# Optimization experiments

Measured on AMD Instinct MI355X. Metric: run time of the kernel, lower is better.

The kernel has to match this reference:

```python
import jax, jax.numpy as jnp
from jax import lax
import numpy as np


D_MODEL = 2048
BATCH = 4
SEQ = 2048
DEPTH = 4

GRID_W = 64
CTX_LEN = 256
F32 = jnp.float32

N_BRANCH = 4
RMS_EPS = 1e-6
CONV_DIM = 512
CONV_WIDTH = 31
LN_EPS = 1e-5
SSD_HEADS = 12
SSD_HEAD_DIM = 64
SSD_DIM = SSD_HEADS * SSD_HEAD_DIM
SSD_GROUPS = 4
SSD_STATE = 128
SSD_CONV = 5
SSD_CHUNK = 128
SSD_XBC = SSD_DIM + 2 * SSD_GROUPS * SSD_STATE
SSD_IN = SSD_DIM + SSD_XBC + 2 * SSD_HEADS
FOURIER_GROUPS = 4
FOURIER_GROUP_DIM = 128
FOURIER_DIM = FOURIER_GROUPS * FOURIER_GROUP_DIM
RWKV_HEADS = 8
RWKV_HEAD_DIM = 64
RWKV_DIM = RWKV_HEADS * RWKV_HEAD_DIM
DECAY_LORA = 64
ICL_LORA = 64
GATE_LORA = 128
GN_EPS = 64e-5
RWKV_IN = 3 * RWKV_DIM + 2 * DECAY_LORA + ICL_LORA + GATE_LORA
RWKV_OFFSETS = [RWKV_DIM, 2 * RWKV_DIM, 3 * RWKV_DIM, 3 * RWKV_DIM + DECAY_LORA, 3 * RWKV_DIM + 2 * DECAY_LORA, 3 * RWKV_DIM + 2 * DECAY_LORA + ICL_LORA]
REC_IN = SSD_IN + RWKV_IN
IN_OFFSETS = [SSD_IN, REC_IN, REC_IN + 2 * CONV_DIM, REC_IN + 2 * CONV_DIM + FOURIER_DIM]
IN_DIM = REC_IN + 2 * CONV_DIM + FOURIER_DIM + N_BRANCH * D_MODEL
D_FF = 4 * D_MODEL


def rms_norm(v, g):
    vf = v.astype(F32)
    y = vf * lax.rsqrt(jnp.mean(vf * vf, axis=-1, keepdims=True) + RMS_EPS)
    return (y * g.astype(F32)).astype(v.dtype)


def layer_norm(v, g, b, eps):
    vf = v.astype(F32)
    mu = jnp.mean(vf, axis=-1, keepdims=True)
    var = jnp.mean(jnp.square(vf - mu), axis=-1, keepdims=True)
    return ((vf - mu) * lax.rsqrt(var + eps) * g.astype(F32) + b.astype(F32)).astype(v.dtype)


def _flip(t):
    return jnp.flip(t, axis=1)


def dwconv1d(v, w, bias):
    k, ch = w.shape
    y = lax.conv_general_dilated(v, w.astype(v.dtype)[:, None, :], (1,), [((k - 1) // 2, k // 2)],
                                 dimension_numbers=('NWC', 'WIO', 'NWC'), feature_group_count=ch)
    return y + bias.astype(v.dtype)


def token_shift(v):
    z = jnp.zeros_like(v[:, :1])
    prev = jnp.concatenate([z, v[:, :-1]], axis=1)
    nxt = jnp.concatenate([v[:, 1:], z], axis=1)
    return 0.5 * (prev + nxt) - v


def to_cols(t, rows):
    b, l, ch = t.shape
    return t.reshape(b, rows, GRID_W, ch).transpose(0, 2, 1, 3).reshape(b, l, ch)


def to_rows(t, rows):
    b, l, ch = t.shape
    return t.reshape(b, GRID_W, rows, ch).transpose(0, 2, 1, 3).reshape(b, l, ch)


def segsum(a):
    t = a.shape[-1]
    cs = jnp.cumsum(a, axis=-1)
    diff = cs[..., :, None] - cs[..., None, :]
    return jnp.where(jnp.tril(jnp.ones((t, t), dtype=bool)), diff, -jnp.inf)


def ssd_scan(xs, dt, A, Bm, Cm, h0, need_y):
    b, l, nh, p = xs.shape
    g, n = Bm.shape[2], Bm.shape[3]
    r = nh // g
    c, q = l // SSD_CHUNK, SSD_CHUNK
    xd = (xs * dt[..., None]).reshape(b, c, q, g, r, p)
    a = (dt * A).reshape(b, c, q, g, r)
    a_cs = jnp.cumsum(a, axis=2)
    Bc = Bm.reshape(b, c, q, g, n)
    decay_s = jnp.exp(a_cs[:, :, -1:] - a_cs)
    states = jnp.einsum('bcsgn,bcsgrp->bcgrpn', Bc, xd * decay_s[..., None])
    states = jnp.concatenate([h0.reshape(b, 1, g, r, p, n), states], axis=1)
    chunk_tot = jnp.pad(a_cs[:, :, -1], ((0, 0), (1, 0), (0, 0), (0, 0))).transpose(0, 2, 3, 1)
    decay_c = jnp.exp(segsum(chunk_tot))
    states = jnp.einsum('bgrzc,bcgrpn->bzgrpn', decay_c, states)
    final = states[:, -1].reshape(b, nh, p, n)
    if not need_y:
        return None, final
    Cc = Cm.reshape(b, c, q, g, n)
    L = jnp.exp(segsum(a.transpose(0, 3, 4, 1, 2)))
    CB = jnp.einsum('bclgn,bcsgn->bgcls', Cc, Bc)
    y_diag = jnp.einsum('bgrcls,bcsgrp->bclgrp', CB[:, :, None] * L, xd)
    y_off = jnp.einsum('bclgn,bcgrpn->bclgrp', Cc, states[:, :-1]) * jnp.exp(a_cs)[..., None]
    return (y_diag + y_off).reshape(b, l, nh, p), final


def ssd_branch(u, uc, ctx_out, conv_w, conv_b, A_log, dt_bias, D_skip, norm_g, w_out):
    A = -jnp.exp(A_log.astype(F32))
    dtb = dt_bias.astype(F32)
    Dsk = D_skip.astype(F32)[:, None]

    def prep(v):
        b, l, _ = v.shape
        z, xbc, dt = jnp.split(v, [SSD_DIM, SSD_DIM + SSD_XBC], axis=-1)
        xbc = jax.nn.silu(dwconv1d(xbc, conv_w, conv_b)).astype(F32)
        xs, Bm, Cm = jnp.split(xbc, [SSD_DIM, SSD_DIM + SSD_GROUPS * SSD_STATE], axis=-1)
        xs = xs.reshape(b, l, SSD_HEADS, SSD_HEAD_DIM)
        Bm = Bm.reshape(b, l, SSD_GROUPS, SSD_STATE)
        Cm = Cm.reshape(b, l, SSD_GROUPS, SSD_STATE)
        dt = jax.nn.softplus(dt.astype(F32).reshape(b, l, 2, SSD_HEADS) + dtb)
        return z, xs, Bm, Cm, dt

    def run(v, h0f, h0b, need_y):
        z, xs, Bm, Cm, dt = prep(v)
        yf, sf = ssd_scan(xs, dt[:, :, 0], A[0], Bm, Cm, h0f, need_y)
        yb, sb = ssd_scan(_flip(xs), _flip(dt[:, :, 1]), A[1], _flip(Bm), _flip(Cm), h0b, need_y)
        if not need_y:
            return None, sf, sb
        y = yf + _flip(yb) + Dsk * xs
        y = y.reshape(z.shape).astype(z.dtype) * jax.nn.silu(z)
        return rms_norm(y, norm_g) @ w_out, sf, sb

    h0 = jnp.zeros((u.shape[0], SSD_HEADS, SSD_HEAD_DIM, SSD_STATE), F32)
    yc, sf, sb = run(uc, h0, h0, ctx_out)
    y, _, _ = run(u, sf, sb, True)
    return y, yc


def rwkv7_scan(r, w, k, v, kk, ka, S0, readout):
    def step(S, inp):
        r_t, w_t, k_t, v_t, kk_t, ka_t = inp
        sa = jnp.einsum('bhvk,bhk->bhv', S, -kk_t)
        S = S * w_t[:, :, None, :] + sa[..., None] * ka_t[:, :, None, :] + v_t[..., None] * k_t[:, :, None, :]
        y = jnp.einsum('bhvk,bhk->bhv', S, r_t) if readout else None
        return S, y
    seq = tuple(jnp.moveaxis(t, 1, 0) for t in (r, w, k, v, kk, ka))
    S, ys = lax.scan(step, S0, seq)
    return (jnp.moveaxis(ys, 0, 1) if readout else None), S


def rwkv_branch(u, uc, rows, ctx_out, mu, w0, w2, a0, a2, g2, k_k, k_a, r_k, ln_g, ln_b, w_out):
    def prep(v):
        b, l, _ = v.shape
        v = v + token_shift(v) * mu
        r, k, vv, wf, wb, al, gl = jnp.split(v, RWKV_OFFSETS, axis=-1)
        heads = lambda t: t.astype(F32).reshape(b, l, RWKV_HEADS, RWKV_HEAD_DIM)

        def decay(lo, d):
            wl = -jax.nn.softplus(-(w0[d] + jnp.tanh(lo) @ w2[d])) - 0.5
            return heads(jnp.exp(-jnp.exp(wl.astype(F32))))
        a = jax.nn.sigmoid(a0 + al @ a2)
        kk = heads(k * k_k)
        kk = kk * lax.rsqrt(jnp.sum(kk * kk, axis=-1, keepdims=True) + 1e-12)
        kmod = heads(k * (1 + (a - 1) * k_a))
        g = jax.nn.sigmoid(gl) @ g2
        return heads(r), decay(wf, 0), decay(wb, 1), kmod, heads(vv), kk, kk * heads(a), g

    def run(v, S0f, S0b, need_y):
        b, l, _ = v.shape
        r, wf, wb, k, vv, kk, ka, g = prep(v)
        yf, Sf = rwkv7_scan(r, wf, k, vv, kk, ka, S0f, need_y)
        yb, Sb = rwkv7_scan(*(_flip(t) for t in (r, wb, k, vv, kk, ka)), S0b, need_y)
        if not need_y:
            return None, Sf, Sb
        y = yf + _flip(yb)
        m = jnp.mean(y, axis=-1, keepdims=True)
        var = jnp.mean(jnp.square(y - m), axis=-1, keepdims=True)
        y = ((y - m) * lax.rsqrt(var + GN_EPS)).reshape(b, l, RWKV_DIM) * ln_g + ln_b
        bonus = (jnp.sum(r * k * r_k, axis=-1, keepdims=True) * vv).reshape(b, l, RWKV_DIM)
        return ((y + bonus) * g).astype(v.dtype), Sf, Sb

    S0 = jnp.zeros((u.shape[0], RWKV_HEADS, RWKV_HEAD_DIM, RWKV_HEAD_DIM), F32)
    oc, Sf, Sb = run(uc, S0, S0, ctx_out)
    o, _, _ = run(to_cols(u, rows), Sf, Sb, True)
    y = to_rows(o, rows) @ w_out
    yc = oc @ w_out if ctx_out else None
    return y, yc


def conformer_branch(u, seg, conv_w, conv_b, ln_g, ln_b, w_out):
    b, l, _ = u.shape
    val, gate = jnp.split(u, 2, axis=-1)
    v = (val * jax.nn.sigmoid(gate)).reshape(-1, seg, CONV_DIM)
    v = dwconv1d(v, conv_w, conv_b).reshape(b, l, CONV_DIM)
    v = layer_norm(v, ln_g, ln_b, LN_EPS)
    return jax.nn.silu(v) @ w_out


def fourier_branch(u, w_out):
    b, l, _ = u.shape
    uf = u.astype(F32).reshape(b, l, FOURIER_GROUPS, FOURIER_GROUP_DIM)
    y = jnp.fft.fftn(uf, axes=(1, 3), norm='ortho').real
    return y.reshape(b, l, FOURIER_DIM).astype(u.dtype) @ w_out


def gated_merge(gate_pre, branches, w_o):
    b, l, _ = gate_pre.shape
    gates = jax.nn.sigmoid(gate_pre).reshape(b, l, N_BRANCH, D_MODEL)
    m = gates[:, :, 0] * branches[0]
    for i in range(1, N_BRANCH):
        m = m + gates[:, :, i] * branches[i]
    return m @ w_o


def hybrid_mixer(h, hc, rows, ctx_out, w_in, conv_p, ssd_p, fourier_out, rwkv_p, w_o):
    u = h @ w_in
    uc = hc @ (w_in if ctx_out else w_in[:, :REC_IN])
    u_ssd, u_rwkv, u_conv, u_fft, u_gate = jnp.split(u, IN_OFFSETS, axis=-1)
    uc_ssd, uc_rwkv = uc[..., :SSD_IN], uc[..., SSD_IN:REC_IN]
    p_ssd, pc_ssd = ssd_branch(u_ssd, uc_ssd, ctx_out, *ssd_p)
    p_rwkv, pc_rwkv = rwkv_branch(u_rwkv, uc_rwkv, rows, ctx_out, *rwkv_p)
    p_conv = conformer_branch(u_conv, GRID_W, *conv_p)
    p_fft = fourier_branch(u_fft, fourier_out)
    y = gated_merge(u_gate, (p_conv, p_ssd, p_fft, p_rwkv), w_o)
    if not ctx_out:
        return y, None
    uc_conv, uc_fft, uc_gate = uc[..., IN_OFFSETS[1]:IN_OFFSETS[2]], uc[..., IN_OFFSETS[2]:IN_OFFSETS[3]], uc[..., IN_OFFSETS[3]:]
    pc_conv = conformer_branch(uc_conv, uc_conv.shape[1], *conv_p)
    pc_fft = fourier_branch(uc_fft, fourier_out)
    yc = gated_merge(uc_gate, (pc_conv, pc_ssd, pc_fft, pc_rwkv), w_o)
    return y, yc


def sq_relu_mlp(h, w_up, w_down):
    return jnp.square(jax.nn.relu(h @ w_up)) @ w_down


def setup_inputs(seed: int = 0) -> dict:
    key = jax.random.key(seed)
    ks = iter(jax.random.split(key, 48))
    nrm = lambda shape, scale: jax.random.normal(next(ks), shape, F32) * scale
    L, D = DEPTH, D_MODEL
    x = nrm((BATCH, SEQ, D), 1.0)
    c = nrm((BATCH, D), 1.0)
    ctx = nrm((BATCH, CTX_LEN, D), 1.0)
    c_ctx = nrm((D,), 1.0)
    mod_w = nrm((L, D, 6 * D), 0.5 * D ** -0.5)
    mod_b = nrm((L, 6 * D), 0.02)
    norm_g = 1.0 + nrm((L, 4, D), 0.02)
    w_in = nrm((L, D, IN_DIM), D ** -0.5)
    conv_w = nrm((L, CONV_WIDTH, CONV_DIM), CONV_WIDTH ** -0.5)
    conv_b = nrm((L, CONV_DIM), 0.02)
    conv_ln_g = 1.0 + nrm((L, CONV_DIM), 0.02)
    conv_ln_b = nrm((L, CONV_DIM), 0.02)
    conv_out = nrm((L, CONV_DIM, D), CONV_DIM ** -0.5)
    ssd_conv_w = nrm((L, SSD_CONV, SSD_XBC), SSD_CONV ** -0.5)
    ssd_conv_b = nrm((L, SSD_XBC), 0.02)
    ssd_A_log = jnp.log(jax.random.uniform(next(ks), (L, 2, SSD_HEADS), F32, 1.0, 16.0))
    dt0 = jnp.exp(jax.random.uniform(next(ks), (L, 2, SSD_HEADS), F32, float(np.log(1e-3)), float(np.log(1e-1))))
    ssd_dt_bias = dt0 + jnp.log(-jnp.expm1(-dt0))
    ssd_D = 1.0 + nrm((L, SSD_HEADS), 0.1)
    ssd_norm_g = 1.0 + nrm((L, SSD_DIM), 0.02)
    ssd_out = nrm((L, SSD_DIM, D), SSD_DIM ** -0.5)
    fourier_out = nrm((L, FOURIER_DIM, D), FOURIER_DIM ** -0.5)
    rwkv_mu = jax.random.uniform(next(ks), (L, RWKV_IN), F32, 0.0, 1.0)
    rwkv_w0 = nrm((L, 2, RWKV_DIM), 0.5)
    rwkv_w2 = nrm((L, 2, DECAY_LORA, RWKV_DIM), 0.1 * DECAY_LORA ** -0.5)
    rwkv_a0 = nrm((L, RWKV_DIM), 0.1)
    rwkv_a2 = nrm((L, ICL_LORA, RWKV_DIM), 0.1 * ICL_LORA ** -0.5)
    rwkv_g2 = nrm((L, GATE_LORA, RWKV_DIM), GATE_LORA ** -0.5)
    rwkv_k_k = 0.85 + nrm((L, RWKV_DIM), 0.02)
    rwkv_k_a = 1.0 + nrm((L, RWKV_DIM), 0.02)
    rwkv_r_k = nrm((L, RWKV_HEADS, RWKV_HEAD_DIM), 0.1)
    rwkv_ln_g = 1.0 + nrm((L, RWKV_DIM), 0.02)
    rwkv_ln_b = nrm((L, RWKV_DIM), 0.02)
    rwkv_out = nrm((L, RWKV_DIM, D), RWKV_DIM ** -0.5)
    w_o = nrm((L, D, D), D ** -0.5)
    mlp_up = nrm((L, D, D_FF), D ** -0.5)
    mlp_down = nrm((L, D_FF, D), D_FF ** -0.5)
    return {'x': x, 'c': c, 'ctx': ctx, 'c_ctx': c_ctx, 'mod_w': mod_w, 'mod_b': mod_b,
            'norm_g': norm_g, 'w_in': w_in,
            'conv_w': conv_w, 'conv_b': conv_b, 'conv_ln_g': conv_ln_g, 'conv_ln_b': conv_ln_b, 'conv_out': conv_out,
            'ssd_conv_w': ssd_conv_w, 'ssd_conv_b': ssd_conv_b, 'ssd_A_log': ssd_A_log, 'ssd_dt_bias': ssd_dt_bias,
            'ssd_D': ssd_D, 'ssd_norm_g': ssd_norm_g, 'ssd_out': ssd_out,
            'fourier_out': fourier_out,
            'rwkv_mu': rwkv_mu, 'rwkv_w0': rwkv_w0, 'rwkv_w2': rwkv_w2, 'rwkv_a0': rwkv_a0, 'rwkv_a2': rwkv_a2,
            'rwkv_g2': rwkv_g2, 'rwkv_k_k': rwkv_k_k, 'rwkv_k_a': rwkv_k_a, 'rwkv_r_k': rwkv_r_k,
            'rwkv_ln_g': rwkv_ln_g, 'rwkv_ln_b': rwkv_ln_b, 'rwkv_out': rwkv_out,
            'w_o': w_o, 'mlp_up': mlp_up, 'mlp_down': mlp_down}


def reference(x, c, ctx, c_ctx, mod_w, mod_b, norm_g, w_in,
              conv_w, conv_b, conv_ln_g, conv_ln_b, conv_out,
              ssd_conv_w, ssd_conv_b, ssd_A_log, ssd_dt_bias, ssd_D, ssd_norm_g, ssd_out,
              fourier_out,
              rwkv_mu, rwkv_w0, rwkv_w2, rwkv_a0, rwkv_a2, rwkv_g2, rwkv_k_k, rwkv_k_a, rwkv_r_k,
              rwkv_ln_g, rwkv_ln_b, rwkv_out,
              w_o, mlp_up, mlp_down):
    rows = x.shape[1] // GRID_W
    xc = ctx
    silu_c = jax.nn.silu(c)
    silu_cc = jax.nn.silu(c_ctx)
    for i in range(DEPTH):
        last = i == DEPTH - 1
        mod = silu_c @ mod_w[i] + mod_b[i]
        modc = silu_cc @ mod_w[i] + mod_b[i]
        sh1, sc1, g1, sh2, sc2, g2 = jnp.split(mod[:, None, :], 6, axis=-1)
        csh1, csc1, cg1, csh2, csc2, cg2 = jnp.split(modc, 6, axis=-1)
        conv_p = (conv_w[i], conv_b[i], conv_ln_g[i], conv_ln_b[i], conv_out[i])
        ssd_p = (ssd_conv_w[i], ssd_conv_b[i], ssd_A_log[i], ssd_dt_bias[i], ssd_D[i], ssd_norm_g[i], ssd_out[i])
        rwkv_p = (rwkv_mu[i], rwkv_w0[i], rwkv_w2[i], rwkv_a0[i], rwkv_a2[i], rwkv_g2[i], rwkv_k_k[i],
                  rwkv_k_a[i], rwkv_r_k[i], rwkv_ln_g[i], rwkv_ln_b[i], rwkv_out[i])
        h = rms_norm(x, norm_g[i, 0]) * (1 + sc1) + sh1
        hc = rms_norm(xc, norm_g[i, 0]) * (1 + csc1) + csh1
        y, yc = hybrid_mixer(h, hc, rows, not last, w_in[i], conv_p, ssd_p, fourier_out[i], rwkv_p, w_o[i])
        x = x + g1 * rms_norm(y, norm_g[i, 1])
        h = rms_norm(x, norm_g[i, 2]) * (1 + sc2) + sh2
        x = x + g2 * rms_norm(sq_relu_mlp(h, mlp_up[i], mlp_down[i]), norm_g[i, 3])
        if not last:
            xc = xc + cg1 * rms_norm(yc, norm_g[i, 1])
            hc = rms_norm(xc, norm_g[i, 2]) * (1 + csc2) + csh2
            xc = xc + cg2 * rms_norm(sq_relu_mlp(hc, mlp_up[i], mlp_down[i]), norm_g[i, 3])
    return x
```

## Files before the change

### kernel.hip

```cpp
#include <hip/hip_runtime.h>
#include <cstdio>
#include <cstdint>
namespace pg8 {
#define PG8_LAS __attribute__((address_space(3)))
typedef unsigned short bf16_t;
typedef short bf16x8 __attribute__((ext_vector_type(8)));
typedef float f32x4 __attribute__((ext_vector_type(4)));
typedef unsigned u32x4 __attribute__((ext_vector_type(4)));
constexpr int BM = 256, BK = 64, HALF = 128, HTB = HALF * BK * 2  , STAGE_BYTES = 8 * HTB, NXCD = 8, WGM = 8;

__host__ __device__ __forceinline__ int lds_byte(int r, int c) { const int st = (r >> 4) * 2 + (c >> 5), rr = r & 15, cc = c & 31, ob = rr * 64 + cc * 2; return st * 1024 + (ob ^ (((ob >> 9) & 1) << 5)); }
__host__ __device__ __forceinline__ void stage_rc(int b, int& R, int& C) { const int st = b / 1024, sb = b % 1024, swz = sb ^ (((sb >> 9) & 1) << 5); R = (st >> 1) * 16 + swz / 64; C = (st & 1) * 32 + (swz % 64) / 2; }
__host__ __device__ __forceinline__ int perm32(int rho) { const int n = rho >> 4, i = rho & 15; return 8 * (i >> 2) + 4 * n + (i & 3); }

struct Unit { int pm, pn, kind; };
struct Gemm { const bf16_t* A; const bf16_t* Bt; int M, N, K; };

struct StaticOrder {
    int nM, nN, nwg, G, c;
    __host__ __device__ void init(int M, int N, int G_, int c_) { nM = M / BM; nN = N / BM; nwg = nM * nN; G = G_; c = c_; }
    __host__ __device__ bool next(int i, Unit& u) const {
        const long L = (long)i * G + c; if (L >= nwg) return false;
        int wgid = (int)L; { const int q = nwg / NXCD, r = nwg % NXCD, xcd = wgid % NXCD, off = wgid / NXCD; wgid = (xcd < r ? xcd * (q + 1) : r * (q + 1) + (xcd - r) * q) + off; }
        const int nig = WGM * nN, gid = wgid / nig, fm = gid * WGM, gsz = (nM - fm) < WGM ? (nM - fm) : WGM;
        u.pm = fm + ((wgid % nig) % gsz); u.pn = (wgid % nig) / gsz; return true;
    }
    __device__ __forceinline__ void a_ready(const Unit&) const {}
    __device__ __forceinline__ void done(const Unit&) const {}
};
typedef float f32x2n __attribute__((ext_vector_type(2))); typedef __bf16 bf16x2n __attribute__((ext_vector_type(2)));
__device__ __forceinline__ unsigned cvt_pk_bf16(float lo, float hi) { const bf16x2n r = __builtin_convertvector((f32x2n){lo, hi}, bf16x2n); return __builtin_bit_cast(unsigned, r); }
typedef float f32x2 __attribute__((ext_vector_type(2)));
template <class Epi, class Sched, bool ALIGN_EPI = false, bool SP2 = false>
__device__ __forceinline__ void gemm_phase(PG8_LAS unsigned char* lds, const int ldk  , const Sched& S, const Epi& E, const int wave_id) {
    unsigned z_ = 0u; asm volatile("" : "+v"(z_)); const int lane_ = (int)__builtin_amdgcn_mbcnt_hi(~0u, __builtin_amdgcn_mbcnt_lo(~0u, z_)); int wid_ = wave_id; asm volatile("" : "+s"(wid_)); const int wid = wid_, lane = lane_, tid = wid * 64 + lane, wr = wid >> 2, wc = wid & 3, fr = lane & 15, fq = lane >> 4;
    const int K = ldk; int nt;
    unsigned voffA[2], voffB[2];
#pragma unroll
    for (int i = 0; i < 2; ++i) { int R, C; stage_rc(tid * 16 + i * 8192, R, C); const int Rb = Epi::PERM ? ((R & ~31) + perm32(R & 31)) : R;
        voffA[i] = (unsigned)(R * K + C) * 2u; voffB[i] = (unsigned)(Rb * K + C) * 2u; }
    const size_t kstep = (size_t)(BK * 2);
    const size_t hstep = (size_t)HALF * K * 2;
    const unsigned ldsw = (unsigned)wid * 1024u;
    const int aoff = lds_byte(wr * 64 + fr, fq * 8), boff = lds_byte(wc * 32 + fr, fq * 8);
#define PG8_SA(b, h) (((b) * 2 + (h)) * HTB)
#define PG8_SB(b, h) ((4 + (b) * 2 + (h)) * HTB)
#define PG8_STAGE(bufoff, gbase, voff) do { _Pragma("unroll") for (int _i = 0; _i < 2; ++_i) \
        __builtin_amdgcn_global_load_lds((const unsigned*)((const char*)(gbase) + (voff)[_i]), (PG8_LAS unsigned*)(lds + (bufoff) + ldsw + _i * 8192), 16, 0, 0); } while (0)
#define PG8_LDA(dst, b, h) do { _Pragma("unroll") for (int m = 0; m < 4; ++m) _Pragma("unroll") for (int k = 0; k < 2; ++k) dst[m][k] = *(const PG8_LAS bf16x8*)(lds + PG8_SA(b, h) + aoff + m * 2048 + k * 1024); } while (0)
#define PG8_LDB(dst, b, h) do { _Pragma("unroll") for (int n = 0; n < 2; ++n) _Pragma("unroll") for (int k = 0; k < 2; ++k) dst[n][k] = *(const PG8_LAS bf16x8*)(lds + PG8_SB(b, h) + boff + n * 2048 + k * 1024); } while (0)
#define PG8_MMA(ai, bj, At, Bt) do { __builtin_amdgcn_s_setprio(1); _Pragma("unroll") for (int m = 0; m < 4; ++m) _Pragma("unroll") for (int n = 0; n < 2; ++n) _Pragma("unroll") for (int k = 0; k < 2; ++k) \
        acc[ai][bj][m][n] = __builtin_amdgcn_mfma_f32_16x16x32_bf16(Bt[n][k], At[m][k], acc[ai][bj][m][n], 0, 0, 0); __builtin_amdgcn_s_setprio(0); } while (0)
#define PG8_WAIT_V(n) asm volatile("s_waitcnt vmcnt(" #n ")" ::: "memory")
#define PG8_WAIT_L(n) asm volatile("s_waitcnt lgkmcnt(" #n ")" ::: "memory")
#define PG8_BAR __builtin_amdgcn_s_barrier()
#define PG8_SCHED __builtin_amdgcn_sched_barrier(0)
    Unit cur, nxt; int ui = 0;
    if (!S.next(0, cur)) return;
    f32x4 acc[2][2][4][2];
#pragma unroll
    for (int a = 0; a < 2; ++a)
#pragma unroll
        for (int b = 0; b < 2; ++b)
#pragma unroll
            for (int m = 0; m < 4; ++m)
#pragma unroll
                for (int n = 0; n < 2; ++n) acc[a][b][m][n] = (f32x4){0.f, 0.f, 0.f, 0.f};
    bf16x8 At[4][2], B0[2][2], B1[2][2];
    const char* cA = S.abase(cur); const char* cB = S.bbase(cur); nt = S.nt(cur);
    S.a_ready(cur);
    if constexpr (SP2) {
        PG8_STAGE(PG8_SB(0, 0), cB, voffB); PG8_STAGE(PG8_SB(0, 1), cB + hstep, voffB); PG8_STAGE(PG8_SA(0, 0), cA, voffA); PG8_STAGE(PG8_SA(0, 1), cA + hstep, voffA);
        if (wr == 1) PG8_BAR;
        PG8_WAIT_V(2); PG8_BAR;
        PG8_STAGE(PG8_SB(1, 0), cB + kstep, voffB); PG8_STAGE(PG8_SA(1, 0), cA + kstep, voffA); PG8_STAGE(PG8_SB(1, 1), cB + hstep + kstep, voffB);
        PG8_WAIT_V(6); PG8_BAR;
    } else {
        PG8_STAGE(PG8_SB(0, 0), cB, voffB); PG8_STAGE(PG8_SA(0, 0), cA, voffA); PG8_STAGE(PG8_SB(0, 1), cB + hstep, voffB); PG8_STAGE(PG8_SA(0, 1), cA + hstep, voffA);
        if (wr == 1) PG8_BAR;
        PG8_WAIT_V(4); PG8_BAR;
        PG8_STAGE(PG8_SB(1, 0), cB + kstep, voffB); PG8_STAGE(PG8_SA(1, 0), cA + kstep, voffA); PG8_STAGE(PG8_SB(1, 1), cB + hstep + kstep, voffB);
        PG8_WAIT_V(6); PG8_BAR;
    }
    for (;;) {
        const bool has_next = S.next(ui + 1, nxt);
        const char* nA = has_next ? S.abase(nxt) : cA; const char* nB = has_next ? S.bbase(nxt) : cB;
        for (int t = 0; t < nt; t += 2) {
            const bool last = (t == nt - 2);
            const char* a1 = cA + (size_t)(t + 1) * kstep;
            const char* a2 = last ? nA : cA + (size_t)(t + 2) * kstep; const char* b2 = last ? nB : cB + (size_t)(t + 2) * kstep;
            const char* a3 = a2 + kstep; const char* b3 = b2 + kstep;
            if (last && has_next) S.a_ready(nxt);
            if constexpr (Epi::HOOK) E.khook(acc, cur, t, wr, wc, fr, fq);
            if constexpr (SP2) {
            PG8_LDB(B0, 0, 0); PG8_LDB(B1, 0, 1); PG8_SCHED; PG8_LDA(At, 0, 0); PG8_STAGE(PG8_SA(1, 1), a1 + hstep, voffA);
            PG8_WAIT_V(8); PG8_WAIT_L(0); PG8_BAR; PG8_MMA(0, 0, At, B0); PG8_MMA(0, 1, At, B1); PG8_BAR; PG8_SCHED;
            PG8_LDA(At, 0, 1); PG8_STAGE(PG8_SB(0, 0), b2, voffB); PG8_STAGE(PG8_SB(0, 1), b2 + hstep, voffB); PG8_STAGE(PG8_SA(0, 0), a2, voffA);
            PG8_WAIT_V(8); PG8_WAIT_L(0); PG8_BAR; PG8_MMA(1, 0, At, B0); PG8_MMA(1, 1, At, B1); PG8_BAR; PG8_SCHED;
            PG8_LDB(B0, 1, 0); PG8_LDB(B1, 1, 1); PG8_SCHED; PG8_LDA(At, 1, 0); PG8_STAGE(PG8_SA(0, 1), a2 + hstep, voffA);
            PG8_WAIT_V(8); PG8_WAIT_L(0); PG8_BAR; PG8_MMA(0, 0, At, B0); PG8_MMA(0, 1, At, B1); PG8_BAR; PG8_SCHED;
            PG8_LDA(At, 1, 1); PG8_STAGE(PG8_SB(1, 0), b3, voffB); PG8_STAGE(PG8_SB(1, 1), b3 + hstep, voffB); PG8_STAGE(PG8_SA(1, 0), a3, voffA);
            PG8_WAIT_V(8); PG8_WAIT_L(0); PG8_BAR; PG8_MMA(1, 0, At, B0); PG8_MMA(1, 1, At, B1); PG8_BAR; PG8_SCHED;
            } else {
            PG8_LDB(B0, 0, 0); PG8_SCHED; PG8_LDA(At, 0, 0); PG8_STAGE(PG8_SA(1, 1), a1 + hstep, voffA);
            PG8_WAIT_L(8); PG8_BAR; PG8_WAIT_L(0); PG8_MMA(0, 0, At, B0); PG8_BAR; PG8_SCHED;
            PG8_LDB(B1, 0, 1); PG8_STAGE(PG8_SB(0, 0), b2, voffB);
            PG8_BAR; PG8_WAIT_L(0); PG8_MMA(0, 1, At, B1); PG8_BAR;
            PG8_LDA(At, 0, 1); PG8_STAGE(PG8_SA(0, 0), a2, voffA);
            PG8_BAR; PG8_WAIT_L(0); PG8_MMA(1, 0, At, B0); PG8_BAR; PG8_SCHED;
            PG8_STAGE(PG8_SB(0, 1), b2 + hstep, voffB);
            PG8_WAIT_V(6); PG8_BAR; PG8_MMA(1, 1, At, B1); PG8_BAR;
            PG8_LDB(B0, 1, 0); PG8_SCHED; PG8_LDA(At, 1, 0); PG8_STAGE(PG8_SA(0, 1), a2 + hstep, voffA);
            PG8_WAIT_L(8); PG8_BAR; PG8_WAIT_L(0); PG8_MMA(0, 0, At, B0); PG8_BAR; PG8_SCHED;
            PG8_LDB(B1, 1, 1); PG8_STAGE(PG8_SB(1, 0), b3, voffB);
            PG8_BAR; PG8_WAIT_L(0); PG8_MMA(0, 1, At, B1); PG8_BAR;
            PG8_LDA(At, 1, 1); PG8_STAGE(PG8_SA(1, 0), a3, voffA);
            PG8_BAR; PG8_WAIT_L(0); PG8_MMA(1, 0, At, B0); PG8_BAR; PG8_SCHED;
            PG8_STAGE(PG8_SB(1, 1), b3 + hstep, voffB);
            PG8_WAIT_V(6); PG8_BAR; PG8_MMA(1, 1, At, B1); PG8_BAR;
            }
        }
        if constexpr (ALIGN_EPI) { if (wr == 0) PG8_BAR; }
        if constexpr (!Epi::AFTER_DRAIN) { E(acc, cur, wr, wc, fr, fq); S.done(cur); }
        if (!has_next) break;
#pragma unroll
        for (int a = 0; a < 2; ++a)
#pragma unroll
            for (int b = 0; b < 2; ++b)
#pragma unroll
                for (int m = 0; m < 4; ++m)
#pragma unroll
                    for (int n = 0; n < 2; ++n) acc[a][b][m][n] = (f32x4){0.f, 0.f, 0.f, 0.f};
        cur = nxt; cA = nA; cB = nB; ++ui; nt = S.nt(cur);
        if constexpr (ALIGN_EPI) { if (wr == 1) PG8_BAR; }
    }
    PG8_WAIT_V(0);
    if constexpr (!ALIGN_EPI) { if (wr == 0) PG8_BAR; }
    PG8_BAR;
    if constexpr (Epi::AFTER_DRAIN) { E.fused(acc, cur, wr, wc, fr, fq, lds, wid, lane); S.done(cur); }
#undef PG8_SA
#undef PG8_SB
#undef PG8_STAGE
#undef PG8_LDA
#undef PG8_LDB
#undef PG8_MMA
#undef PG8_WAIT_V
#undef PG8_WAIT_L
#undef PG8_BAR
#undef PG8_SCHED
}
}

namespace pg8 {
__device__ __forceinline__ float sigm(float x) { return __builtin_amdgcn_rcpf(1.f + __expf(-x)); }
__device__ __forceinline__ f32x4 sigm4(f32x4 v) { return (f32x4){sigm(v[0]), sigm(v[1]), sigm(v[2]), sigm(v[3])}; }
__device__ __forceinline__ u32x4 pack8(f32x4 v0, f32x4 v1) { u32x4 w; w.x = cvt_pk_bf16(v0[0], v0[1]); w.y = cvt_pk_bf16(v0[2], v0[3]); w.z = cvt_pk_bf16(v1[0], v1[1]); w.w = cvt_pk_bf16(v1[2], v1[3]); return w; }
__device__ __forceinline__ float bflo(unsigned u) { return __uint_as_float(u << 16); }
__device__ __forceinline__ float bfhi(unsigned u) { return __uint_as_float(u & 0xffff0000u); }


struct TileMap {
    int nM, nN, nwg;
    __device__ __forceinline__ void init(int nM_, int nN_) { nM = nM_; nN = nN_; nwg = nM_ * nN_; }
    __device__ __forceinline__ void map(int L, int& pm, int& pn) const {
        int wgid = L; { const int q = nwg / NXCD, r = nwg % NXCD, xcd = wgid % NXCD, off = wgid / NXCD; wgid = (xcd < r ? xcd * (q + 1) : r * (q + 1) + (xcd - r) * q) + off; }
        const int nig = WGM * nN, gid = wgid / nig, fm = gid * WGM, gsz = (nM - fm) < WGM ? (nM - fm) : WGM;
        pm = fm + ((wgid % nig) % gsz); pn = (wgid % nig) / gsz;
    }
};
struct Sched2 {
    const char *A0, *B0, *A1, *B1; size_t tstep; int ntk; TileMap t0, t1; int G, c;
    int pn_off0 = 0, first = 0, limit = 0x7fffffff;
    __device__ __forceinline__ bool next(int i, Unit& u) const { const int L = first + i * G + c;
        if (L >= limit) return false;
        if (L < t0.nwg) { t0.map(L, u.pm, u.pn); u.pn += pn_off0; u.kind = 0; return true; }
        if (L - t0.nwg < t1.nwg) { t1.map(L - t0.nwg, u.pm, u.pn); u.kind = 1; return true; }
        return false; }
    __device__ __forceinline__ const char* abase(const Unit& u) const { return (u.kind ? A1 : A0) + (size_t)u.pm * tstep; }
    __device__ __forceinline__ const char* bbase(const Unit& u) const { return (u.kind ? B1 : B0) + (size_t)u.pn * tstep; }
    __device__ __forceinline__ int nt(const Unit&) const { return ntk; }
    __device__ __forceinline__ void a_ready(const Unit&) const {}
    __device__ __forceinline__ void done(const Unit&) const {}
};
struct SchedSplit {
    const char *A, *B; size_t tstep; int ntk; TileMap tm; int nctx, G, c;
    __device__ __forceinline__ bool next(int i, Unit& u) const { const int L = i * G + c;
        if (L < 256) { tm.map(L, u.pm, u.pn); u.kind = 0; return true; }
        const int e = L - 256; if (e < nctx) { const int tile = e & 31; u.pm = 32 + (tile >> 3); u.pn = tile & 7; u.kind = 1 + (e >> 5); return true; }
        return false; }
    __device__ __forceinline__ const char* abase(const Unit& u) const { return A + (size_t)u.pm * tstep + (u.kind ? (size_t)(u.kind - 1) * (ntk / 8) * 128 : 0); }
    __device__ __forceinline__ const char* bbase(const Unit& u) const { return B + (size_t)u.pn * tstep + (u.kind ? (size_t)(u.kind - 1) * (ntk / 8) * 128 : 0); }
    __device__ __forceinline__ int nt(const Unit& u) const { return u.kind ? ntk / 8 : ntk; }
    __device__ __forceinline__ void a_ready(const Unit&) const {}
    __device__ __forceinline__ void done(const Unit&) const {}
};
struct EpiInproj {
    static constexpr bool PERM = true, AFTER_DRAIN = false, HOOK = false;
    bf16_t* U; float* MISC; int ldu;
    __device__ __forceinline__ void operator()(const f32x4 (&acc)[2][2][4][2], const Unit& u, int wr, int wc, int fr, int fq) const {
        const int row0 = u.pm * BM + wr * 64 + fr, cl = wc * 32 + 8 * fq;
        if (u.pn == 16 || u.pn == 17) {
#pragma unroll
            for (int ai = 0; ai < 2; ++ai)
#pragma unroll
                for (int m = 0; m < 4; ++m) { float* rowp = MISC + (size_t)(row0 + ai * HALF + m * 16) * 512 + (u.pn - 16) * BM + cl;
#pragma unroll
                    for (int bj = 0; bj < 2; ++bj) { *(f32x4*)(rowp + bj * HALF) = acc[ai][bj][m][0]; *(f32x4*)(rowp + bj * HALF + 4) = acc[ai][bj][m][1]; } }
        } else {
            const bool sg = u.pn >= 22;
#pragma unroll
            for (int ai = 0; ai < 2; ++ai)
#pragma unroll
                for (int m = 0; m < 4; ++m) { bf16_t* rowp = U + (size_t)(row0 + ai * HALF + m * 16) * ldu + u.pn * BM + cl;
#pragma unroll
                    for (int bj = 0; bj < 2; ++bj) { f32x4 v0 = acc[ai][bj][m][0], v1 = acc[ai][bj][m][1];
                        if (sg) { v0 = sigm4(v0); v1 = sigm4(v1); }
                        *(u32x4*)(rowp + bj * HALF) = pack8(v0, v1); } }
        }
    }
};
struct EpiBf {
    static constexpr bool PERM = true, AFTER_DRAIN = false, HOOK = false;
    int kind; bf16_t* O0; bf16_t* O1;
    __device__ __forceinline__ void operator()(const f32x4 (&acc)[2][2][4][2], const Unit& u, int wr, int wc, int fr, int fq) const {
        bf16_t* base; size_t pitch;
        if (kind == 0) {
            const int half = u.pm >> 1, chb = (u.pm & 1) * 256;
            if (u.pn < 32) { const int b = u.pn >> 3, l0 = (u.pn & 7) * 256; pitch = 4096; base = O0 + ((size_t)(b * 512 + chb) * 2 + half) * 2048 + l0; }
            else { const int b = u.pn - 32; pitch = 512; base = O1 + ((size_t)(b * 512 + chb) * 2 + half) * 256; }
        } else if (kind == 1) { const int b = u.pn >> 1; pitch = 2304; base = O0 + (size_t)(b * 2048 + u.pm * 256) * 2304 + 1280 + (u.pn & 1) * 256; }
        else if (kind == 2) { const int b = u.pn >> 1; pitch = 2304; base = O0 + (size_t)(8192 + b * 256) * 2304 + 1280 + (u.pn & 1) * 256; }
        else { pitch = 8192; base = O0 + (size_t)(u.pm * 256) * 8192 + u.pn * 256; }
        const int r0 = wr * 64 + fr, cl = wc * 32 + 8 * fq;
#pragma unroll
        for (int ai = 0; ai < 2; ++ai)
#pragma unroll
            for (int m = 0; m < 4; ++m) { bf16_t* rowp = base + (size_t)(r0 + ai * HALF + m * 16) * pitch + cl;
#pragma unroll
                for (int bj = 0; bj < 2; ++bj) { f32x4 v0 = acc[ai][bj][m][0], v1 = acc[ai][bj][m][1];
                    if (kind == 3) { v0 = __builtin_elementwise_max(v0, (f32x4){0.f, 0.f, 0.f, 0.f}); v1 = __builtin_elementwise_max(v1, (f32x4){0.f, 0.f, 0.f, 0.f}); v0 = v0 * v0; v1 = v1 * v1; }
                    *(u32x4*)(rowp + bj * HALF) = pack8(v0, v1); } }
    }
};
struct EpiChain {
    static constexpr bool PERM = true, AFTER_DRAIN = false, HOOK = true;
    const bf16_t* G; int ldg; bf16_t* Mo;
    __device__ __forceinline__ void khook(f32x4 (&acc)[2][2][4][2], const Unit& u, int t, int wr, int wc, int fr, int fq) const {
        if (t != 8 && t != 20 && t != 28) return;
        const int i = (t == 8) ? 0 : (t == 20 ? 1 : 2);
        int row0 = u.pm * BM + wr * 64 + fr; const int col0 = u.pn * BM + wc * 32 + 8 * fq + i * 2048;
        asm volatile("" : "+v"(row0));
#pragma unroll
        for (int ai = 0; ai < 2; ++ai)
#pragma unroll
            for (int m = 0; m < 4; ++m) { const bf16_t* gp = G + (size_t)(row0 + ai * HALF + m * 16) * ldg + col0;
#pragma unroll
                for (int bj = 0; bj < 2; ++bj) { const u32x4 g = *(const u32x4*)(gp + bj * HALF), h = *(const u32x4*)(gp + bj * HALF + 2048);
                    const unsigned gw[4] = {g.x, g.y, g.z, g.w}, hw[4] = {h.x, h.y, h.z, h.w};
#pragma unroll
                    for (int e2 = 0; e2 < 4; ++e2) { const float r0 = fmaxf(bflo(gw[e2]), 1e-6f) * __builtin_amdgcn_rcpf(fmaxf(bflo(hw[e2]), 1e-6f)), r1 = fmaxf(bfhi(gw[e2]), 1e-6f) * __builtin_amdgcn_rcpf(fmaxf(bfhi(hw[e2]), 1e-6f));
                        acc[ai][bj][m][e2 >> 1][(e2 & 1) * 2] *= r0; acc[ai][bj][m][e2 >> 1][(e2 & 1) * 2 + 1] *= r1; } }
                asm volatile("" ::: "memory"); }
    }
    __device__ __forceinline__ void operator()(const f32x4 (&acc)[2][2][4][2], const Unit& u, int wr, int wc, int fr, int fq) const {
        const int row0 = u.pm * BM + wr * 64 + fr, col0 = u.pn * BM + wc * 32 + 8 * fq;
#pragma unroll
        for (int ai = 0; ai < 2; ++ai)
#pragma unroll
            for (int m = 0; m < 4; ++m) { const size_t row = (size_t)(row0 + ai * HALF + m * 16);
#pragma unroll
                for (int bj = 0; bj < 2; ++bj) { const int col = col0 + bj * HALF;
                    const u32x4 g = *(const u32x4*)(G + row * ldg + col + 3 * 2048);
                    const f32x4 v0 = acc[ai][bj][m][0] * (f32x4){fmaxf(bflo(g.x), 1e-6f), fmaxf(bfhi(g.x), 1e-6f), fmaxf(bflo(g.y), 1e-6f), fmaxf(bfhi(g.y), 1e-6f)};
                    const f32x4 v1 = acc[ai][bj][m][1] * (f32x4){fmaxf(bflo(g.z), 1e-6f), fmaxf(bfhi(g.z), 1e-6f), fmaxf(bflo(g.w), 1e-6f), fmaxf(bfhi(g.w), 1e-6f)};
                    *(u32x4*)(Mo + row * 2048 + col) = pack8(v0, v1); } }
    }
};
struct EpiF32 {
    static constexpr bool PERM = false, AFTER_DRAIN = false, HOOK = false;
    float* C; float* YC;
    __device__ __forceinline__ void operator()(const f32x4 (&acc)[2][2][4][2], const Unit& u, int wr, int wc, int fr, int fq) const {
        const int row0 = u.pm * BM + wr * 64 + fr, col0 = u.pn * BM + wc * 32 + 4 * fq;
        float* base = u.kind ? (YC + (size_t)(u.kind - 1) * 1024 * 2048 + (size_t)(row0 - 8192) * 2048) : (C + (size_t)row0 * 2048);
#pragma unroll
        for (int ai = 0; ai < 2; ++ai)
#pragma unroll
            for (int m = 0; m < 4; ++m) { float* rowp = base + (size_t)(ai * HALF + m * 16) * 2048 + col0;
#pragma unroll
                for (int bj = 0; bj < 2; ++bj)
#pragma unroll
                    for (int n = 0; n < 2; ++n) *(f32x4*)(rowp + bj * HALF + n * 16) = acc[ai][bj][m][n]; }
    }
};
struct EpiIn2 {
    static constexpr bool PERM = true, AFTER_DRAIN = false, HOOK = false;
    EpiInproj e0; EpiBf e1;
    __device__ __forceinline__ void operator()(const f32x4 (&acc)[2][2][4][2], const Unit& u, int wr, int wc, int fr, int fq) const { if (u.kind == 0) e0(acc, u, wr, wc, fr, fq); else e1(acc, u, wr, wc, fr, fq); }
};
}

#define GAS __attribute__((address_space(1)))
#define LAS __attribute__((address_space(3)))
typedef unsigned short bf16;
typedef unsigned v4u __attribute__((ext_vector_type(4)));
typedef unsigned v2u __attribute__((ext_vector_type(2)));
typedef float f32x4 __attribute__((ext_vector_type(4)));
typedef float f32x2 __attribute__((ext_vector_type(2)));
constexpr int NWAVES = 8, NTHR = 512;
constexpr int DM = 2048, NBATCH = 4, LSEQ = 2048, LCTX = 256, DEPTH = 4;
constexpr int TLAT = NBATCH * LSEQ, TCTX = NBATCH * LCTX, TT = TLAT + TCTX;
constexpr int IN_DIM = 14168, DFF = 8192;
constexpr int NU = 13824;
constexpr int UZ = 0, UXBC = 768, URKV = 2560, UMISC = 4096, UCONV = 4608, UGATE = 5632;
constexpr int S_RKV = 2584, S_DT = 2560, S_WF = 4120, S_CONV = 4440, S_FFT = 5464, S_GATE = 5976;
constexpr int RJ = LCTX + LSEQ;
enum { I_X = 0, I_C, I_CTX, I_CCTX, I_MODW, I_MODB, I_NORMG, I_WIN, I_CONVW, I_CONVB, I_CLNG, I_CLNB, I_CONVOUT, I_SCW, I_SCB, I_SALOG, I_SDTB, I_SD, I_SNG, I_SOUT,
       I_FOUT, I_RMU, I_RW0, I_RW2, I_RA0, I_RA2, I_RG2, I_RKK, I_RKA, I_RRK, I_RLNG, I_RLNB, I_ROUT, I_WO, I_UP, I_DOWN, N_IN };
constexpr size_t MiB = 1u << 20;
constexpr size_t OFF_CTL = 0, CTL_BYTES = 1 * MiB;
constexpr size_t OFF_MODV = 1 * MiB;
constexpr size_t OFF_DFTL = 2 * MiB;
constexpr size_t OFF_DFTC = 18 * MiB;
constexpr size_t OFF_W = 20 * MiB, W_LAYER = 139 * MiB;
constexpr size_t WO_IN = 0, WO_FFT = 54 * MiB, WO_CAT = 58 * MiB  , WO_O = 67 * MiB, WO_UP = 75 * MiB, WO_DN = 107 * MiB;
constexpr size_t OFF_X = 576 * MiB;
constexpr size_t OFF_H = 648 * MiB;
constexpr size_t OFF_U = 684 * MiB;
constexpr size_t OFF_HB = OFF_U;
constexpr size_t OFF_MISC = 927 * MiB;
constexpr size_t OFF_VTL = 945 * MiB;
constexpr size_t OFF_VTC = 961 * MiB;
constexpr size_t OFF_ACAT = 963 * MiB;
constexpr int AC_CONV = 0, AC_SSD = 512, AC_FFT = 1280, AC_RWKV = 1792, ACW = 2304;
constexpr size_t OFF_XBC = 1004 * MiB;
constexpr size_t OFF_DTA = 1036 * MiB;
constexpr size_t OFF_YSSD = 1038 * MiB;
constexpr size_t OFF_RW = 1092 * MiB, RW_ARR = 18 * MiB;
constexpr size_t OFF_RCH = OFF_RW;
constexpr size_t OFF_RSC = 1254 * MiB;
constexpr size_t OFF_YRW = 1255 * MiB;
constexpr size_t OFF_MBUF = 1291 * MiB;
constexpr size_t OFF_M = 1363 * MiB;
constexpr size_t OFF_Y = 1399 * MiB;
constexpr size_t OFF_WLT = 1471 * MiB;
constexpr size_t OFF_YC = 1473 * MiB;
constexpr size_t WS_END = 1537 * MiB;
constexpr int CW_Q = 8192;
constexpr int CW_BAR = 4096;
constexpr int RING_BYTES = 131072, MISC_OFF = RING_BYTES + 320, LDS_BYTES = 147456;

__device__ __forceinline__ float bf2f(unsigned short b) { return __uint_as_float((unsigned)b << 16); }
__device__ __forceinline__ float bflo(unsigned u) { return __uint_as_float(u << 16); }
__device__ __forceinline__ float bfhi(unsigned u) { return __uint_as_float(u & 0xffff0000u); }
__device__ __forceinline__ unsigned f2bf(float f) { unsigned u = __builtin_bit_cast(unsigned, f); return (u + 0x7fffu + ((u >> 16) & 1u)) >> 16; }
typedef __bf16 bf16x2_t __attribute__((ext_vector_type(2)));
__device__ __forceinline__ unsigned pk2(float lo, float hi) { const bf16x2_t r = __builtin_convertvector((f32x2){lo, hi}, bf16x2_t); return __builtin_bit_cast(unsigned, r); }
__device__ __forceinline__ float sigmoidf_(float x) { return 1.f / (1.f + __expf(-x)); }
__device__ __forceinline__ float siluf_(float x) { return x / (1.f + __expf(-x)); }
__device__ __forceinline__ float softplusf_(float x) { return fmaxf(x, 0.f) + log1pf(__expf(-fabsf(x))); }
template <int CTRL> __device__ __forceinline__ float dpp_add(float x) { return x + __int_as_float(__builtin_amdgcn_update_dpp(0, __float_as_int(x), CTRL, 0xf, 0xf, true)); }
__device__ __forceinline__ float sum8(float x) { x = dpp_add<0xB1>(x); x = dpp_add<0x4E>(x); x = dpp_add<0x141>(x); return x; }
__device__ __forceinline__ float row16_sum(float x) { x = sum8(x); x = dpp_add<0x140>(x); return x; }
__device__ __forceinline__ float wave_sum(float v) {
    const float r = row16_sum(v);
    return (__int_as_float(__builtin_amdgcn_readlane(__float_as_int(r), 0)) + __int_as_float(__builtin_amdgcn_readlane(__float_as_int(r), 16))) +
           (__int_as_float(__builtin_amdgcn_readlane(__float_as_int(r), 32)) + __int_as_float(__builtin_amdgcn_readlane(__float_as_int(r), 48)));
}
#define LDS_WAIT() asm volatile("s_waitcnt lgkmcnt(0)" ::: "memory")

struct Args { const float* in[N_IN]; float* out; unsigned char* ws; int ph_lo, ph_hi; };
typedef const __attribute__((address_space(4))) Args* KArgs;
__device__ __forceinline__ KArgs kargs() { KArgs p = (KArgs)__builtin_amdgcn_kernarg_segment_ptr(); asm volatile("" : "+s"(p)); return p; }
#define PH_IDS unsigned z_ = 0u; asm volatile("" : "+v"(z_)); const int lane_ = (int)__builtin_amdgcn_mbcnt_hi(~0u, __builtin_amdgcn_mbcnt_lo(~0u, z_)); int wv_ = wave0; asm volatile("" : "+s"(wv_)); const int lane = lane_, wave = wv_, tid = wv_ * 64 + lane_; (void)lane; (void)wave; (void)tid;

__device__ __forceinline__ int inmap(int n) {
    if (n < 2560) return n;
    if (n < 4096) return S_RKV + (n - 2560);
    if (n < 4608) { const int m = n - 4096; if (m < 24) return S_DT + m; if (m < 64) return -1; if (m < 384) return S_WF + (m - 64); return -1; }
    if (n < 5632) return S_CONV + (n - 4608);
    return S_GATE + (n - 5632);
}
__device__ __forceinline__ int rwkv_tok(int b, int j) { if (j < LCTX) return TLAT + b * LCTX + j; const int s = j - LCTX; return b * LSEQ + (s & 31) * 64 + (s >> 5); }

__device__ __forceinline__ void transpose_item(const float* W, int ldw, int Nsrc, bf16* WT, int k0, int n0, bool mapped, LAS float* scr, int lane, int koff = 0) {
    const int nn = lane & 31; const int sc = mapped ? inmap(n0 + nn) : (n0 + nn);
    float v[32];
#pragma unroll
    for (int i = 0; i < 32; ++i) { const int kk = 2 * i + (lane >> 5); v[i] = (sc >= 0) ? W[(size_t)(k0 + kk) * Nsrc + sc] : 0.f; }
#pragma unroll
    for (int i = 0; i < 32; ++i) { const int kk = 2 * i + (lane >> 5); scr[kk * 33 + nn] = v[i]; }
    LDS_WAIT();
    const int c = lane & 7;
#pragma unroll
    for (int j = 0; j < 4; ++j) { const int n = (lane >> 3) + 8 * j; const LAS float* s = scr + (8 * c) * 33 + n;
        v4u o; o.x = pk2(s[0 * 33], s[1 * 33]); o.y = pk2(s[2 * 33], s[3 * 33]); o.z = pk2(s[4 * 33], s[5 * 33]); o.w = pk2(s[6 * 33], s[7 * 33]);
        *(v4u*)(WT + (size_t)(n0 + n) * ldw + koff + k0 + 8 * c) = o; }
    LDS_WAIT();
}
constexpr int IT_IN = 32 * (NU / 32), IT_CO = 8 * 64, IT_SO = 12 * 64, IT_FO = 8 * 64, IT_RO = 8 * 64, IT_O = 32 * 64, IT_UP = 32 * 256, IT_DN = 128 * 64;
constexpr int IT_LAYER = IT_IN + IT_CO + IT_SO + IT_FO + IT_RO + IT_O + IT_UP + IT_DN;

__device__ __forceinline__ void p0_prologue(KArgs a, LAS unsigned char* lds, int bid, int G, const int wave0) {
    PH_IDS
    unsigned char* ws = a->ws;
    {
        LAS float* sc = (LAS float*)lds;
        LAS float* part = (LAS float*)(lds + 40960);
        for (int i = tid; i < 5 * DM; i += NTHR) { const float v = (i < 4 * DM) ? a->in[I_C][i] : a->in[I_CCTX][i - 4 * DM]; sc[i] = siluf_(v); }
        __syncthreads();
        float* MODV = (float*)(ws + OFF_MODV);
        for (int it = bid; it < DEPTH * 192; it += G) {
            const int l = it / 192, j = (it % 192) * 64 + lane;
            const float* wp = a->in[I_MODW] + (size_t)l * DM * 12288 + (size_t)(wave * 256) * 12288 + j;
            float acc[5] = {0.f, 0.f, 0.f, 0.f, 0.f};
#pragma unroll 1
            for (int k0 = 0; k0 < 256; k0 += 32) { float w[32];
#pragma unroll
                for (int k = 0; k < 32; ++k) w[k] = wp[(size_t)(k0 + k) * 12288];
#pragma unroll
                for (int k = 0; k < 32; ++k)
#pragma unroll
                    for (int r = 0; r < 5; ++r) acc[r] += sc[r * DM + wave * 256 + k0 + k] * w[k]; }
#pragma unroll
            for (int r = 0; r < 5; ++r) part[(wave * 5 + r) * 64 + lane] = acc[r];
            __syncthreads();
            if (tid < 320) { const int r = tid >> 6, jj = tid & 63; float s = 0.f;
#pragma unroll
                for (int w = 0; w < 8; ++w) s += part[(w * 5 + r) * 64 + jj];
                const int jo = (it % 192) * 64 + jj; MODV[((size_t)l * 5 + r) * 12288 + jo] = s + a->in[I_MODB][l * 12288 + jo]; }
            __syncthreads();
        }
    }
    {
        LAS float* wt = (LAS float*)lds;
        LAS float* ctab = (LAS float*)(lds + 32768);
        LAS float* scr = (LAS float*)(lds + 32768 + 512 + wave * 8448);
        __syncthreads();
        if (tid < 128) ctab[tid] = cospif((float)tid * (1.f / 64.f));
        for (int it = bid; it < DEPTH * 32 * 4; it += G) {
            const int l = it / 128, kb = (it % 128) / 4, g = it % 4, k0 = kb * 64;
            __syncthreads();
            for (int i = tid; i < 64 * 32; i += NTHR) { const int kk = i >> 5, c4 = i & 31;
                *(LAS f32x4*)(wt + kk * 128 + c4 * 4) = *(const f32x4*)(a->in[I_WIN] + ((size_t)l * DM + k0 + kk) * IN_DIM + S_FFT + g * 128 + c4 * 4); }
            __syncthreads();
            const int half = wave >> 2, cp = (wave & 3) * 32 + (lane & 31), n0 = half * 512 + g * 128 + (wave & 3) * 32;
#pragma unroll 1
            for (int i = 0; i < 32; ++i) { const int kk = 2 * i + (lane >> 5); float s = 0.f;
#pragma unroll 8
                for (int c = 0; c < 128; ++c) s += wt[kk * 128 + c] * ctab[(c * cp - 32 * half) & 127];
                scr[kk * 33 + (lane & 31)] = s; }
            LDS_WAIT();
            bf16* WT = (bf16*)(ws + OFF_W + (size_t)l * W_LAYER + WO_FFT);
            const int c = lane & 7;
#pragma unroll
            for (int j = 0; j < 4; ++j) { const int n = (lane >> 3) + 8 * j; const LAS float* s = scr + (8 * c) * 33 + n;
                v4u o; o.x = pk2(s[0 * 33], s[1 * 33]); o.y = pk2(s[2 * 33], s[3 * 33]); o.z = pk2(s[4 * 33], s[5 * 33]); o.w = pk2(s[6 * 33], s[7 * 33]);
                *(v4u*)(WT + (size_t)(n0 + n) * DM + k0 + 8 * c) = o; }
            LDS_WAIT();
        }
        __syncthreads();
    }
    const int gw = bid * NWAVES + wave, NGW = G * NWAVES;
    {
        LAS float* scr = (LAS float*)(lds + wave * 8448);
        for (int it = gw; it < DEPTH * IT_LAYER; it += NGW) {
            const int l = it / IT_LAYER; int r = it % IT_LAYER; unsigned char* wl = ws + OFF_W + (size_t)l * W_LAYER;
            if (r < IT_IN) { const int kb = r / (NU / 32), nb = r % (NU / 32); transpose_item(a->in[I_WIN] + (size_t)l * DM * IN_DIM, DM, IN_DIM, (bf16*)(wl + WO_IN), kb * 64, nb * 32, true, scr, lane); continue; } r -= IT_IN;
            if (r < IT_CO) { transpose_item(a->in[I_CONVOUT] + (size_t)l * 512 * DM, ACW, DM, (bf16*)(wl + WO_CAT), (r / 64) * 64, (r % 64) * 32, false, scr, lane, AC_CONV); continue; } r -= IT_CO;
            if (r < IT_SO) { transpose_item(a->in[I_SOUT] + (size_t)l * 768 * DM, ACW, DM, (bf16*)(wl + WO_CAT), (r / 64) * 64, (r % 64) * 32, false, scr, lane, AC_SSD); continue; } r -= IT_SO;
            if (r < IT_FO) { transpose_item(a->in[I_FOUT] + (size_t)l * 512 * DM, ACW, DM, (bf16*)(wl + WO_CAT), (r / 64) * 64, (r % 64) * 32, false, scr, lane, AC_FFT); continue; } r -= IT_FO;
            if (r < IT_RO) { transpose_item(a->in[I_ROUT] + (size_t)l * 512 * DM, ACW, DM, (bf16*)(wl + WO_CAT), (r / 64) * 64, (r % 64) * 32, false, scr, lane, AC_RWKV); continue; } r -= IT_RO;
            if (r < IT_O) { transpose_item(a->in[I_WO] + (size_t)l * DM * DM, DM, DM, (bf16*)(wl + WO_O), (r / 64) * 64, (r % 64) * 32, false, scr, lane); continue; } r -= IT_O;
            if (r < IT_UP) { transpose_item(a->in[I_UP] + (size_t)l * DM * DFF, DM, DFF, (bf16*)(wl + WO_UP), (r / 256) * 64, (r % 256) * 32, false, scr, lane); continue; } r -= IT_UP;
            transpose_item(a->in[I_DOWN] + (size_t)l * DFF * DM, DFF, DM, (bf16*)(wl + WO_DN), (r / 64) * 64, (r % 64) * 32, false, scr, lane);
        }
    }
    {
        const int gt = bid * NTHR + tid, NGT = G * NTHR;
        bf16* FL = (bf16*)(ws + OFF_DFTL); bf16* FC = (bf16*)(ws + OFF_DFTC);
        { bf16* WLT = (bf16*)(ws + OFF_WLT);
          for (int i = gt; i < DEPTH * 512 * 320; i += NGT) { const int l = i / (512 * 320), c = (i / 320) % 512, j = i % 320; float v;
              if (j < 64) v = a->in[I_RW2][((size_t)(l * 2 + 0) * 64 + j) * 512 + c]; else if (j < 128) v = a->in[I_RW2][((size_t)(l * 2 + 1) * 64 + (j - 64)) * 512 + c];
              else if (j < 192) v = a->in[I_RA2][((size_t)l * 64 + (j - 128)) * 512 + c]; else v = a->in[I_RG2][((size_t)l * 128 + (j - 192)) * 512 + c];
              WLT[i] = (bf16)f2bf(v); } }
        for (int i = gt; i < 2048 * 512; i += NGT) { const int lp = i >> 9, k8 = (i & 511) * 8; unsigned o[4];
#pragma unroll
            for (int e = 0; e < 4; ++e) { float v[2];
#pragma unroll
                for (int q = 0; q < 2; ++q) { const int k = k8 + 2 * e + q; const int m = (lp * (k & 2047)) & 2047; float sn, cs; sincospif((float)m * (1.f / 1024.f), &sn, &cs); v[q] = (k < 2048 ? cs : -sn) * (1.f / 512.f); }
                o[e] = pk2(v[0], v[1]); }
            *(v4u*)(FL + (size_t)lp * 4096 + k8) = (v4u){o[0], o[1], o[2], o[3]}; }
        for (int i = gt; i < 256 * 64; i += NGT) { const int lp = i >> 6, k8 = (i & 63) * 8; unsigned o[4];
#pragma unroll
            for (int e = 0; e < 4; ++e) { float v[2];
#pragma unroll
                for (int q = 0; q < 2; ++q) { const int k = k8 + 2 * e + q; const int m = (lp * (k & 255)) & 255; float sn, cs; sincospif((float)m * (1.f / 128.f), &sn, &cs); v[q] = (k < 256 ? cs : -sn) * 0.005524271728f; }
                o[e] = pk2(v[0], v[1]); }
            *(v4u*)(FC + (size_t)lp * 512 + k8) = (v4u){o[0], o[1], o[2], o[3]}; }
        f32x4* X4 = (f32x4*)(ws + OFF_X); const f32x4* x4 = (const f32x4*)a->in[I_X]; const f32x4* c4 = (const f32x4*)a->in[I_CTX];
        for (int i = gt; i < TT * (DM / 4); i += NGT) X4[i] = (i < TLAT * (DM / 4)) ? x4[i] : c4[i - TLAT * (DM / 4)];
    }
}

__device__ __forceinline__ void norm_phase(KArgs a, int mode, const float* gY, const float* gH, const float* modY  , const float* modH  ,
                                           int bid, int G, const int wave0, int nrows, bool split = false  ) {
    PH_IDS
    unsigned char* ws = a->ws; const int gw = bid * NWAVES + wave, NGW = G * NWAVES;
    float* X = (float*)(ws + OFF_X); const float* Y = (const float*)(ws + OFF_Y); bf16* H = (bf16*)(ws + OFF_H);
    for (int row = gw; row < nrows; row += NGW) {
        const int mr = row < TLAT ? (row >> 11) : 4;
        f32x4 x[8];
        const f32x4* xr = (const f32x4*)(X + (size_t)row * DM) + lane;
#pragma unroll
        for (int j = 0; j < 8; ++j) x[j] = xr[64 * j];
        if (mode != 0) {
            const f32x4* yr = (const f32x4*)(Y + (size_t)row * DM) + lane; f32x4 y[8]; float ss = 0.f;
            if (split && row >= TLAT) { const f32x4* yc = (const f32x4*)((const float*)(ws + OFF_YC) + (size_t)(row - TLAT) * DM) + lane;
#pragma unroll
                for (int j = 0; j < 8; ++j) { f32x4 t = yc[64 * j];
#pragma unroll
                    for (int sl = 1; sl < 8; ++sl) t += yc[(size_t)sl * 1024 * 512 + 64 * j];
                    y[j] = t; } }
            else {
#pragma unroll
                for (int j = 0; j < 8; ++j) y[j] = yr[64 * j]; }
#pragma unroll
            for (int j = 0; j < 8; ++j) { ss += (y[j].x * y[j].x + y[j].y * y[j].y) + (y[j].z * y[j].z + y[j].w * y[j].w); }
            const float r = rsqrtf(wave_sum(ss) * (1.f / DM) + 1e-6f);
            const f32x4* gp = (const f32x4*)gY + lane; const f32x4* gt = (const f32x4*)(modY + (size_t)mr * 12288) + lane;
#pragma unroll
            for (int j = 0; j < 8; ++j) x[j] += gt[64 * j] * (y[j] * r * gp[64 * j]);
            if (mode == 1) { f32x4* xw = (f32x4*)(X + (size_t)row * DM) + lane;
#pragma unroll
                for (int j = 0; j < 8; ++j) xw[64 * j] = x[j]; }
            else { f32x4* ow = (f32x4*)(a->out + (size_t)row * DM) + lane;
#pragma unroll
                for (int j = 0; j < 8; ++j) ow[64 * j] = x[j]; }
        }
        if (mode != 2) {
            float ss = 0.f;
#pragma unroll
            for (int j = 0; j < 8; ++j) ss += (x[j].x * x[j].x + x[j].y * x[j].y) + (x[j].z * x[j].z + x[j].w * x[j].w);
            const float r = rsqrtf(wave_sum(ss) * (1.f / DM) + 1e-6f);
            const f32x4* gp = (const f32x4*)gH + lane; const f32x4* sh = (const f32x4*)(modH + (size_t)mr * 12288) + lane; const f32x4* sc = sh + 512;
            v2u* hw = (v2u*)(H + (size_t)row * DM) + lane;
#pragma unroll
            for (int j = 0; j < 8; ++j) { const f32x4 h = (x[j] * r * gp[64 * j]) * (sc[64 * j] + 1.f) + sh[64 * j]; hw[64 * j] = (v2u){pk2(h.x, h.y), pk2(h.z, h.w)}; }
        }
    }
}
#define XB_TMO      128
#define XB_XCNT(j)  (256  + 64 * (j))
#define XB_XSUB(j)  (1280 + 64 * (j))
#define XB_XGEN(j)  (2304 + 64 * (j))
#define XB_TOP      3328
#define XB_TOPGEN   3392
#define XCD_BAR_WORDS 3456
#define XB_SPIN_CAP (1u << 18)

__device__ __forceinline__ unsigned xb_ld(unsigned* p)              { return __hip_atomic_load(p, __ATOMIC_RELAXED, __HIP_MEMORY_SCOPE_AGENT); }
__device__ __forceinline__ unsigned xb_add(unsigned* p, unsigned v) { return __hip_atomic_fetch_add(p, v, __ATOMIC_RELAXED, __HIP_MEMORY_SCOPE_AGENT); }
__device__ __forceinline__ unsigned xb_xcc_id() { return (unsigned)__builtin_amdgcn_s_getreg((3 << 11) | 20) & 0xFu; }
#define XB_SPIN(cond, bar) do { unsigned _sp = 0; while (cond) { __builtin_amdgcn_s_sleep(1); \
    if ((++_sp & 255u) == 0u) { if (xb_ld(&(bar)[XB_TMO])) break; if (_sp > XB_SPIN_CAP) { atomicAdd(&(bar)[XB_TMO], 1u); break; } } } } while (0)

struct XcdBarrier {
    unsigned* bar; unsigned x; int wv;
    volatile LAS unsigned* st;
};

__device__ __forceinline__ bool xb_t0(int wv) { unsigned z_ = 0u; asm volatile("" : "+v"(z_)); return wv == 0 && __builtin_amdgcn_mbcnt_hi(~0u, __builtin_amdgcn_mbcnt_lo(~0u, z_)) == 0u; }
__device__ __forceinline__ XcdBarrier xcd_barrier_post(unsigned* bar, volatile LAS unsigned* st, int wv) {
    XcdBarrier b; b.bar = bar; b.x = xb_xcc_id(); b.st = st; b.wv = wv;
    if (xb_t0(wv)) (void)xb_add(&bar[XB_XCNT(b.x)], 1u);
    return b;
}
__device__ __forceinline__ void xcd_barrier_complete(unsigned* bar, unsigned x, unsigned& nloc, unsigned& nx) {
    const unsigned G = gridDim.x * gridDim.y * gridDim.z;
    unsigned sum, cnt, mine, sp = 0u;
    for (;;) {
        sum = 0u; cnt = 0u; mine = 0u;
#pragma unroll
        for (unsigned j = 0; j < 16; ++j) { const unsigned c = xb_ld(&bar[XB_XCNT(j)]); sum += c; cnt += (c > 0u) ? 1u : 0u; mine = (j == x) ? c : mine; }
        if (sum == G) break;
        __builtin_amdgcn_s_sleep(1);
        if ((++sp & 255u) == 0u) { if (xb_ld(&bar[XB_TMO])) break; if (sp > XB_SPIN_CAP) { atomicAdd(&bar[XB_TMO], 1u); break; } }
    }
    nloc = mine > 0u ? mine : 1u; nx = cnt > 0u ? cnt : 1u;
}

__device__ __forceinline__ void xcd_barrier(const XcdBarrier& b) {
    asm volatile("s_waitcnt vmcnt(0)" ::: "memory");
    __syncthreads();
    if (xb_t0(b.wv)) {
        unsigned* bar = b.bar;
        __builtin_amdgcn_s_waitcnt(0);
        unsigned nloc = b.st[0], nx = b.st[1];
        if (nloc == 0u) { xcd_barrier_complete(bar, b.x, nloc, nx); b.st[0] = nloc; b.st[1] = nx; }
        const unsigned old = xb_add(&bar[XB_XSUB(b.x)], 1u);
        const unsigned gen = old / nloc;
        if (old + 1u == (gen + 1u) * nloc) {
            __builtin_amdgcn_fence(__ATOMIC_RELEASE, "agent");
            asm volatile("s_waitcnt vmcnt(0)" ::: "memory");
            const unsigned og = xb_add(&bar[XB_TOP], 1u);
            const unsigned tg = og / nx;
            if (og + 1u == (tg + 1u) * nx) xb_add(&bar[XB_TOPGEN], 1u);
            else XB_SPIN(xb_ld(&bar[XB_TOPGEN]) == tg, bar);
            __builtin_amdgcn_fence(__ATOMIC_ACQUIRE, "agent");
            xb_add(&bar[XB_XGEN(b.x)], 1u);
            asm volatile("s_waitcnt vmcnt(0)" ::: "memory");
        } else {
            XB_SPIN(xb_ld(&bar[XB_XGEN(b.x)]) == gen, bar);
            __builtin_amdgcn_fence(__ATOMIC_ACQUIRE, "agent");
            asm volatile("s_waitcnt vmcnt(0)" ::: "memory");
        }
    }
    __syncthreads();
}

constexpr int RCH_NT = 0, RCH_RT = 2048, RCH_KST = 4096, RCH_TT = 4608, RCH_ART = 5120, RCH_KRT = 5632, RCH_VM = 6144, RCH_APT = 8192, RCH_KPT = 10240, RCH_GC = 12288, RCH_BYTES = 12544;

typedef short bf16x8 __attribute__((ext_vector_type(8)));
constexpr int RP_PITCH = 516, ACT_PITCH = 328;
__device__ __forceinline__ void rwkv_prep_item(KArgs a, int l, int item, LAS unsigned char* lds, int tid, int lane, int wave) {
    unsigned char* ws = a->ws;
    const bf16* U = (const bf16*)(ws + OFF_U); const float* MISC = (const float*)(ws + OFF_MISC);
    const int b = item / 144, j0 = (item % 144) * 16; const bool isctx = j0 < LCTX;
    LAS float* RP = (LAS float*)lds;
    LAS float* KP = RP + 16 * RP_PITCH; LAS float* VP = KP + 16 * RP_PITCH;
    LAS bf16* ACT = (LAS bf16*)(lds + 3 * 16 * RP_PITCH * 4);
    const float* mu = a->in[I_RMU] + l * 1856;
    for (int idx = tid; idx < 16 * 192; idx += NTHR) { const int i = idx / 192, c8 = idx % 192, jj = j0 + i;
        const bool hp = isctx ? (jj - 1 >= 0) : (jj - 1 >= LCTX), hn = isctx ? (jj + 1 < LCTX) : (jj + 1 < RJ);
        const v4u c = *(const v4u*)(U + (size_t)rwkv_tok(b, jj) * NU + URKV + c8 * 8);
        v4u p = (v4u){0u, 0u, 0u, 0u}, n = p;
        if (hp) p = *(const v4u*)(U + (size_t)rwkv_tok(b, jj - 1) * NU + URKV + c8 * 8);
        if (hn) n = *(const v4u*)(U + (size_t)rwkv_tok(b, jj + 1) * NU + URKV + c8 * 8);
        const f32x4 m0 = *(const f32x4*)(mu + c8 * 8), m1 = *(const f32x4*)(mu + c8 * 8 + 4);
        f32x4 x0 = (f32x4){bflo(c.x), bfhi(c.x), bflo(c.y), bfhi(c.y)}, x1 = (f32x4){bflo(c.z), bfhi(c.z), bflo(c.w), bfhi(c.w)};
        const f32x4 s0 = (f32x4){bflo(p.x) + bflo(n.x), bfhi(p.x) + bfhi(n.x), bflo(p.y) + bflo(n.y), bfhi(p.y) + bfhi(n.y)}, s1 = (f32x4){bflo(p.z) + bflo(n.z), bfhi(p.z) + bfhi(n.z), bflo(p.w) + bflo(n.w), bfhi(p.w) + bfhi(n.w)};
        x0 = x0 + (0.5f * s0 - x0) * m0; x1 = x1 + (0.5f * s1 - x1) * m1;
        const int ch = c8 * 8, reg = ch >> 9; LAS float* dst = (reg == 0 ? RP : (reg == 1 ? KP : VP)) + i * RP_PITCH + (ch & 511);
        *(LAS f32x4*)dst = x0; *(LAS f32x4*)(dst + 4) = x1; }
    for (int idx = tid; idx < 16 * 80; idx += NTHR) { const int i = idx / 80, c4 = idx % 80, jj = j0 + i;
        const bool hp = isctx ? (jj - 1 >= 0) : (jj - 1 >= LCTX), hn = isctx ? (jj + 1 < LCTX) : (jj + 1 < RJ);
        f32x4 x = *(const f32x4*)(MISC + (size_t)rwkv_tok(b, jj) * 512 + 64 + c4 * 4); f32x4 p = (f32x4){0.f, 0.f, 0.f, 0.f}, n = p;
        if (hp) p = *(const f32x4*)(MISC + (size_t)rwkv_tok(b, jj - 1) * 512 + 64 + c4 * 4);
        if (hn) n = *(const f32x4*)(MISC + (size_t)rwkv_tok(b, jj + 1) * 512 + 64 + c4 * 4);
        x = x + (0.5f * (p + n) - x) * *(const f32x4*)(mu + 1536 + c4 * 4);
        const int m = c4 * 4;
        if (m < 128) x = (f32x4){tanhf(x.x), tanhf(x.y), tanhf(x.z), tanhf(x.w)}; else if (m >= 192) x = (f32x4){sigmoidf_(x.x), sigmoidf_(x.y), sigmoidf_(x.z), sigmoidf_(x.w)};
        *(LAS v2u*)(ACT + i * ACT_PITCH + m) = (v2u){pk2(x.x, x.y), pk2(x.z, x.w)}; }
    __syncthreads();
    const int fr = lane & 15, fq = lane >> 4, h = wave;
    f32x4 acc[4][4];
#pragma unroll
    for (int o = 0; o < 4; ++o)
#pragma unroll
        for (int nt = 0; nt < 4; ++nt) acc[o][nt] = (f32x4){0.f, 0.f, 0.f, 0.f};
    {
        const bf16* WLT = (const bf16*)(ws + OFF_WLT) + (size_t)l * 512 * 320 + (size_t)(64 * wave + fr) * 320 + fq * 8;
#pragma unroll
        for (int ks = 0; ks < 10; ++ks) { const int o = ks < 2 ? 0 : (ks < 4 ? 1 : (ks < 6 ? 2 : 3));
            const bf16x8 af = *(const LAS bf16x8*)(ACT + fr * ACT_PITCH + ks * 32 + fq * 8);
#pragma unroll
            for (int nt = 0; nt < 4; ++nt) { const bf16x8 bf = *(const bf16x8*)(WLT + (size_t)nt * 16 * 320 + ks * 32);
                acc[o][nt] = __builtin_amdgcn_mfma_f32_16x16x32_bf16(af, bf, acc[o][nt], 0, 0, 0); } }
    }
    float* RW = (float*)(ws + OFF_RW); constexpr size_t AS = RW_ARR / 4; float* RSC = (float*)(ws + OFF_RSC);
    float w0f[4], w0b[4], a0c[4], kkc[4], kac[4], rkc[4];
#pragma unroll
    for (int nt = 0; nt < 4; ++nt) { const int c = 64 * wave + 16 * nt + fr; w0f[nt] = a->in[I_RW0][(l * 2 + 0) * 512 + c]; w0b[nt] = a->in[I_RW0][(l * 2 + 1) * 512 + c]; a0c[nt] = a->in[I_RA0][l * 512 + c];
        kkc[nt] = a->in[I_RKK][l * 512 + c]; kac[nt] = a->in[I_RKA][l * 512 + c]; rkc[nt] = a->in[I_RRK][l * 512 + c]; }
    float Wd[2][4][4], Rr[4][4], Km[4][4], Nn[4][4], Ka[4][4], Vv[4][4];
#pragma unroll
    for (int i = 0; i < 4; ++i) { const int tok = 4 * fq + i; const size_t R = (size_t)b * RJ + j0 + tok;
        float k[4], av[4], kkv[4]; float ss = 0.f;
#pragma unroll
        for (int nt = 0; nt < 4; ++nt) { const int c = 64 * wave + 16 * nt + fr; Rr[i][nt] = RP[tok * RP_PITCH + c]; k[nt] = KP[tok * RP_PITCH + c]; Vv[i][nt] = VP[tok * RP_PITCH + c];
            av[nt] = sigmoidf_(a0c[nt] + acc[2][nt][i]); kkv[nt] = k[nt] * kkc[nt]; ss += kkv[nt] * kkv[nt]; }
        const float rn = rsqrtf(row16_sum(ss) + 1e-12f);
        float bon = 0.f;
#pragma unroll
        for (int nt = 0; nt < 4; ++nt) { const int c = 64 * wave + 16 * nt + fr;
            Wd[0][i][nt] = __expf(-__expf(-softplusf_(-(w0f[nt] + acc[0][nt][i])) - 0.5f)); Wd[1][i][nt] = __expf(-__expf(-softplusf_(-(w0b[nt] + acc[1][nt][i])) - 0.5f));
            const float kk = kkv[nt] * rn; Km[i][nt] = k[nt] * (1.f + (av[nt] - 1.f) * kac[nt]); Ka[i][nt] = kk * av[nt]; Nn[i][nt] = -kk;
            bon += Rr[i][nt] * Km[i][nt] * rkc[nt];
            float* o = RW + R * 512 + c; o[7 * AS] = Vv[i][nt]; o[8 * AS] = acc[3][nt][i]; }
        bon = row16_sum(bon);
        if (fr == 0) RSC[(size_t)2 * TT * 8 + R * 8 + h] = bon;
    }
    __syncthreads();
    LAS unsigned char* wl_ = lds + wave * 14336;
    LAS bf16* NTl = (LAS bf16*)wl_; LAS bf16* RTl = NTl + 16 * 68; LAS bf16* ATl = RTl + 16 * 68; LAS bf16* KTl = ATl + 16 * 68;
    LAS float* ASl = (LAS float*)(wl_ + 8704);
    LAS float* TTl = (LAS float*)(wl_ + 11264);
    typedef short bf16x4 __attribute__((ext_vector_type(4)));
#pragma unroll
    for (int d = 0; d < 2; ++d) {
        const int cidx = d ? (isctx ? (240 - j0) / 16 : (2544 - j0) / 16) : j0 / 16;
        unsigned char* img = ws + OFF_RCH + ((size_t)((b * 2 + d) * 8 + h) * 144 + cidx) * RCH_BYTES;
        const int laneD = d ? ((3 - fq) * 16 + fr) : lane;
#pragma unroll
        for (int nt = 0; nt < 4; ++nt) {
            float gam[4], gpv[4], G, E;
            if (d == 0) { gam[0] = Wd[0][0][nt]; gam[1] = gam[0] * Wd[0][1][nt]; gam[2] = gam[1] * Wd[0][2][nt]; gam[3] = gam[2] * Wd[0][3][nt]; G = gam[3];
                const float g1 = __int_as_float(__builtin_amdgcn_ds_bpermute((lane - 16) << 2, __float_as_int(G))), g2 = __int_as_float(__builtin_amdgcn_ds_bpermute((lane - 32) << 2, __float_as_int(G))), g3 = __int_as_float(__builtin_amdgcn_ds_bpermute((lane - 48) << 2, __float_as_int(G)));
                E = (fq >= 1 ? g1 : 1.f) * (fq >= 2 ? g2 : 1.f) * (fq >= 3 ? g3 : 1.f);
                gpv[0] = E; gpv[1] = E * gam[0]; gpv[2] = E * gam[1]; gpv[3] = E * gam[2];
#pragma unroll
                for (int i = 0; i < 4; ++i) gam[i] *= E; }
            else { gam[3] = Wd[1][3][nt]; gam[2] = gam[3] * Wd[1][2][nt]; gam[1] = gam[2] * Wd[1][1][nt]; gam[0] = gam[1] * Wd[1][0][nt]; G = gam[0];
                const float g1 = __int_as_float(__builtin_amdgcn_ds_bpermute((lane + 16) << 2, __float_as_int(G))), g2 = __int_as_float(__builtin_amdgcn_ds_bpermute((lane + 32) << 2, __float_as_int(G))), g3 = __int_as_float(__builtin_amdgcn_ds_bpermute((lane + 48) << 2, __float_as_int(G)));
                E = (fq <= 2 ? g1 : 1.f) * (fq <= 1 ? g2 : 1.f) * (fq <= 0 ? g3 : 1.f);
                gpv[3] = E; gpv[2] = E * gam[3]; gpv[1] = E * gam[2]; gpv[0] = E * gam[1];
#pragma unroll
                for (int i = 0; i < 4; ++i) gam[i] *= E; }
            float tot = G * __int_as_float(__builtin_amdgcn_ds_bpermute((lane ^ 16) << 2, __float_as_int(G)));
            tot = tot * __int_as_float(__builtin_amdgcn_ds_bpermute((lane ^ 32) << 2, __float_as_int(tot)));
            float ap[4], kp[4];
#pragma unroll
            for (int i = 0; i < 4; ++i) { const int td = d ? 15 - (4 * fq + i) : 4 * fq + i; const float ig = 1.f / gam[i];
                const float at_ = Ka[i][nt] * ig, kt_ = Km[i][nt] * ig; ap[i] = at_ * tot; kp[i] = kt_ * tot;
                NTl[td * 68 + 16 * nt + fr] = (bf16)f2bf(gpv[i] * Nn[i][nt]); RTl[td * 68 + 16 * nt + fr] = (bf16)f2bf(gam[i] * Rr[i][nt]);
                ATl[td * 68 + 16 * nt + fr] = (bf16)f2bf(at_); KTl[td * 68 + 16 * nt + fr] = (bf16)f2bf(kt_); }
            v2u pa, pk, pv;
            if (d == 0) { pa = (v2u){pk2(ap[0], ap[1]), pk2(ap[2], ap[3])}; pk = (v2u){pk2(kp[0], kp[1]), pk2(kp[2], kp[3])}; pv = (v2u){pk2(Vv[0][nt], Vv[1][nt]), pk2(Vv[2][nt], Vv[3][nt])}; }
            else { pa = (v2u){pk2(ap[3], ap[2]), pk2(ap[1], ap[0])}; pk = (v2u){pk2(kp[3], kp[2]), pk2(kp[1], kp[0])}; pv = (v2u){pk2(Vv[3][nt], Vv[2][nt]), pk2(Vv[1][nt], Vv[0][nt])}; }
            *(v2u*)(img + RCH_APT + nt * 512 + laneD * 8) = pa; *(v2u*)(img + RCH_KPT + nt * 512 + laneD * 8) = pk; *(v2u*)(img + RCH_VM + nt * 512 + laneD * 8) = pv;
            if (fq == 0) *(float*)(img + RCH_GC + (16 * nt + fr) * 4) = tot;
        }
        LDS_WAIT();
#pragma unroll
        for (int kt = 0; kt < 4; ++kt) { *(v2u*)(img + RCH_NT + kt * 512 + lane * 8) = *(const LAS v2u*)(NTl + fr * 68 + 16 * kt + 4 * fq); *(v2u*)(img + RCH_RT + kt * 512 + lane * 8) = *(const LAS v2u*)(RTl + fr * 68 + 16 * kt + 4 * fq); }
        f32x4 cAs = (f32x4){0.f, 0.f, 0.f, 0.f}, cKs = cAs, cAr = cAs, cKr = cAs;
#pragma unroll
        for (int sk = 0; sk < 4; ++sk) { const bf16x4 aA = *(const LAS bf16x4*)(ATl + fr * 68 + 16 * sk + 4 * fq), aK = *(const LAS bf16x4*)(KTl + fr * 68 + 16 * sk + 4 * fq);
            const bf16x4 bN = *(const LAS bf16x4*)(NTl + fr * 68 + 16 * sk + 4 * fq), bR = *(const LAS bf16x4*)(RTl + fr * 68 + 16 * sk + 4 * fq);
            cAs = __builtin_amdgcn_mfma_f32_16x16x16bf16_1k(aA, bN, cAs, 0, 0, 0); cKs = __builtin_amdgcn_mfma_f32_16x16x16bf16_1k(aK, bN, cKs, 0, 0, 0);
            cAr = __builtin_amdgcn_mfma_f32_16x16x16bf16_1k(aA, bR, cAr, 0, 0, 0); cKr = __builtin_amdgcn_mfma_f32_16x16x16bf16_1k(aK, bR, cKr, 0, 0, 0); }
#pragma unroll
        for (int j = 0; j < 4; ++j) { const int ii = 4 * fq + j; if (!(ii < fr)) { cAs[j] = 0.f; cKs[j] = 0.f; } if (!(ii <= fr)) { cAr[j] = 0.f; cKr[j] = 0.f; } }
        *(v2u*)(img + RCH_KST + lane * 8) = (v2u){pk2(cKs[0], cKs[1]), pk2(cKs[2], cKs[3])}; *(v2u*)(img + RCH_ART + lane * 8) = (v2u){pk2(cAr[0], cAr[1]), pk2(cAr[2], cAr[3])};
        *(v2u*)(img + RCH_KRT + lane * 8) = (v2u){pk2(cKr[0], cKr[1]), pk2(cKr[2], cKr[3])};
        *(LAS f32x4*)(ASl + (d * 16 + fr) * 20 + 4 * fq) = cAs;
        LDS_WAIT();
    }
    if (lane < 32) { const int d = lane >> 4, irow = lane & 15; float Tc[16];
#pragma unroll
        for (int t = 0; t < 16; ++t) { float x = (irow == t) ? 1.f : 0.f;
#pragma unroll
            for (int j4 = 0; j4 < (t + 3) / 4; ++j4) { const f32x4 av = *(const LAS f32x4*)(ASl + (d * 16 + t) * 20 + 4 * j4);
#pragma unroll
                for (int e = 0; e < 4; ++e) if (4 * j4 + e < t) x += Tc[4 * j4 + e] * av[e]; }
            Tc[t] = x; TTl[(d * 16 + t) * 20 + irow] = x; } }
    LDS_WAIT();
#pragma unroll
    for (int d = 0; d < 2; ++d) { const int cidx = d ? (isctx ? (240 - j0) / 16 : (2544 - j0) / 16) : j0 / 16;
        unsigned char* img = ws + OFF_RCH + ((size_t)((b * 2 + d) * 8 + h) * 144 + cidx) * RCH_BYTES;
        const f32x4 tv = *(const LAS f32x4*)(TTl + (d * 16 + fr) * 20 + 4 * fq);
        *(v2u*)(img + RCH_TT + lane * 8) = (v2u){pk2(tv[0], tv[1]), pk2(tv[2], tv[3])}; }
    __syncthreads();
}
__device__ __forceinline__ void ssd_prep_item(KArgs a, int l, int item, int tid) {
    unsigned char* ws = a->ws; const bf16* U = (const bf16*)(ws + OFF_U); const float* MISC = (const float*)(ws + OFF_MISC);
    bf16* XBC = (bf16*)(ws + OFF_XBC); float* DTA = (float*)(ws + OFF_DTA);
    const int t0 = item * 16;
    const int seq_lo = t0 < TLAT ? (t0 & ~(LSEQ - 1)) : TLAT + ((t0 - TLAT) & ~(LCTX - 1)), seq_hi = seq_lo + (t0 < TLAT ? LSEQ : LCTX);
    for (int cp = tid; cp < 896; cp += NTHR) {
        float w0[5], w1[5];
#pragma unroll
        for (int j = 0; j < 5; ++j) { const f32x2 w = *(const f32x2*)(a->in[I_SCW] + (size_t)(l * 5 + j) * 1792 + 2 * cp); w0[j] = w.x; w1[j] = w.y; }
        const f32x2 bb = *(const f32x2*)(a->in[I_SCB] + l * 1792 + 2 * cp);
        float i0[20], i1[20];
#pragma unroll
        for (int r = 0; r < 20; ++r) { const int row = t0 - 2 + r; unsigned u = 0u; if (row >= seq_lo && row < seq_hi) u = *(const unsigned*)(U + (size_t)row * NU + UXBC + 2 * cp); i0[r] = bflo(u); i1[r] = bfhi(u); }
#pragma unroll
        for (int o = 0; o < 16; ++o) { float s0 = bb.x, s1 = bb.y;
#pragma unroll
            for (int j = 0; j < 5; ++j) { s0 += w0[j] * i0[o + j]; s1 += w1[j] * i1[o + j]; }
            *(unsigned*)(XBC + (size_t)(t0 + o) * 1792 + 2 * cp) = pk2(siluf_(s0), siluf_(s1)); }
    }
    if (tid < 16 * 24) { const int o = tid / 24, q = tid % 24;
        const float dt = softplusf_(MISC[(size_t)(t0 + o) * 512 + q] + a->in[I_SDTB][l * 24 + q]); const float A = -__expf(a->in[I_SALOG][l * 24 + q]);
        DTA[(size_t)(t0 + o) * 48 + q] = dt; DTA[(size_t)(t0 + o) * 48 + 24 + q] = dt * A; }
}
__device__ __forceinline__ void conv_item(KArgs a, int l, int item, LAS unsigned char* lds, int tid, int lane, int wave) {
    unsigned char* ws = a->ws; const bf16* U = (const bf16*)(ws + OFF_U); bf16* AC = (bf16*)(ws + OFF_ACAT) + AC_CONV;
    int t0, seg_lo, seg_hi;
    if (item < 256) { t0 = item * 32; seg_lo = t0 & ~63; seg_hi = seg_lo + 64; }
    else { const int ci = item - 256; t0 = TLAT + ci * 32; seg_lo = TLAT + (ci >> 3) * LCTX; seg_hi = seg_lo + LCTX; }
    LAS bf16* inimg = (LAS bf16*)lds;
    LAS float* outimg = (LAS float*)(lds + 63488);
    for (int idx = tid; idx < 62 * 64; idx += NTHR) { const int rr = idx >> 6, c8 = idx & 63, row = t0 - 15 + rr;
        v4u o = (v4u){0u, 0u, 0u, 0u};
        if (row >= seg_lo && row < seg_hi) { const v4u va = *(const v4u*)(U + (size_t)row * NU + UCONV + c8 * 8), vg = *(const v4u*)(U + (size_t)row * NU + UCONV + 512 + c8 * 8);
            o.x = pk2(bflo(va.x) * sigmoidf_(bflo(vg.x)), bfhi(va.x) * sigmoidf_(bfhi(vg.x))); o.y = pk2(bflo(va.y) * sigmoidf_(bflo(vg.y)), bfhi(va.y) * sigmoidf_(bfhi(vg.y)));
            o.z = pk2(bflo(va.z) * sigmoidf_(bflo(vg.z)), bfhi(va.z) * sigmoidf_(bfhi(vg.z))); o.w = pk2(bflo(va.w) * sigmoidf_(bflo(vg.w)), bfhi(va.w) * sigmoidf_(bfhi(vg.w))); }
        *(LAS v4u*)(inimg + rr * 512 + c8 * 8) = o; }
    __syncthreads();
    {
        const int c = tid; float w[31];
#pragma unroll
        for (int j = 0; j < 31; ++j) w[j] = a->in[I_CONVW][(size_t)(l * 31 + j) * 512 + c];
        const float bias = a->in[I_CONVB][l * 512 + c];
#pragma unroll 2
        for (int o = 0; o < 32; ++o) { float s = bias;
#pragma unroll
            for (int j = 0; j < 31; ++j) s += w[j] * bf2f(inimg[(o + j) * 512 + c]);
            outimg[o * 512 + c] = s; }
    }
    __syncthreads();
    {
        const f32x4 g0 = *(const f32x4*)(a->in[I_CLNG] + l * 512 + 8 * lane), g1 = *(const f32x4*)(a->in[I_CLNG] + l * 512 + 8 * lane + 4);
        const f32x4 b0 = *(const f32x4*)(a->in[I_CLNB] + l * 512 + 8 * lane), b1 = *(const f32x4*)(a->in[I_CLNB] + l * 512 + 8 * lane + 4);
#pragma unroll
        for (int q = 0; q < 4; ++q) { const int o = wave * 4 + q;
            f32x4 x0 = *(const LAS f32x4*)(outimg + o * 512 + 8 * lane), x1 = *(const LAS f32x4*)(outimg + o * 512 + 8 * lane + 4);
            const float mean = wave_sum((x0.x + x0.y + x0.z + x0.w) + (x1.x + x1.y + x1.z + x1.w)) * (1.f / 512.f);
            x0 = x0 - mean; x1 = x1 - mean;
            const float var = wave_sum((x0.x * x0.x + x0.y * x0.y + x0.z * x0.z + x0.w * x0.w) + (x1.x * x1.x + x1.y * x1.y + x1.z * x1.z + x1.w * x1.w)) * (1.f / 512.f);
            const float rs = rsqrtf(var + 1e-5f);
            x0 = x0 * rs * g0 + b0; x1 = x1 * rs * g1 + b1;
            v4u ov; ov.x = pk2(siluf_(x0.x), siluf_(x0.y)); ov.y = pk2(siluf_(x0.z), siluf_(x0.w)); ov.z = pk2(siluf_(x1.x), siluf_(x1.y)); ov.w = pk2(siluf_(x1.z), siluf_(x1.w));
            *(v4u*)(AC + (size_t)(t0 + o) * ACW + 8 * lane) = ov; }
    }
    __syncthreads();
}

__device__ __forceinline__ int ssd_tok(int b, int dir, int pos) {
    if (pos < LCTX) return TLAT + b * LCTX + (dir ? (LCTX - 1 - pos) : pos);
    const int q = pos - LCTX; return b * LSEQ + (dir ? (LSEQ - 1 - q) : q);
}
__device__ __forceinline__ void post_phase(KArgs a, int l, int bid, int G, const int wave0) {
    PH_IDS
    unsigned char* ws = a->ws; const int gw = bid * NWAVES + wave, NGW = G * NWAVES;
    const bf16* U = (const bf16*)(ws + OFF_U); const bf16* XBC = (const bf16*)(ws + OFF_XBC);
    const float* Y0 = (const float*)(ws + OFF_YSSD); const float* Y1 = Y0 + (size_t)TT * 768; bf16* AS_ = (bf16*)(ws + OFF_ACAT) + AC_SSD;
    for (int row = gw; row < TT; row += NGW) {
        f32x4 y[3]; float ss = 0.f;
#pragma unroll
        for (int j = 0; j < 3; ++j) { const int col = 4 * lane + 256 * j; const float dsk = a->in[I_SD][l * 12 + (col >> 6)];
            const f32x4 yf = *(const f32x4*)(Y0 + (size_t)row * 768 + col), yb = *(const f32x4*)(Y1 + (size_t)row * 768 + col);
            const v2u xs = *(const v2u*)(XBC + (size_t)row * 1792 + col), z = *(const v2u*)(U + (size_t)row * NU + UZ + col);
            f32x4 v = yf + yb + dsk * (f32x4){bflo(xs.x), bfhi(xs.x), bflo(xs.y), bfhi(xs.y)};
            v = v * (f32x4){siluf_(bflo(z.x)), siluf_(bfhi(z.x)), siluf_(bflo(z.y)), siluf_(bfhi(z.y))};
            y[j] = v; ss += (v.x * v.x + v.y * v.y) + (v.z * v.z + v.w * v.w); }
        const float r = rsqrtf(wave_sum(ss) * (1.f / 768.f) + 1e-6f);
#pragma unroll
        for (int j = 0; j < 3; ++j) { const int col = 4 * lane + 256 * j; const f32x4 g = *(const f32x4*)(a->in[I_SNG] + l * 768 + col); const f32x4 o = y[j] * r * g;
            *(v2u*)(AS_ + (size_t)row * ACW + col) = (v2u){pk2(o.x, o.y), pk2(o.z, o.w)}; }
    }
    const float* RW = (const float*)(ws + OFF_RW); constexpr size_t AS = RW_ARR / 4; const float* RSC = (const float*)(ws + OFF_RSC);
    const float* R0 = (const float*)(ws + OFF_YRW); const float* R1 = R0 + (size_t)TT * 512; bf16* AR = (bf16*)(ws + OFF_ACAT) + AC_RWKV;
    for (int row = gw; row < TT; row += NGW) {
        size_t R;
        if (row < TLAT) { const int b = row >> 11, t = row & 2047, rr = t >> 6, cc = t & 63; R = (size_t)b * RJ + LCTX + cc * 32 + rr; }
        else { const int b = (row - TLAT) >> 8, jj = (row - TLAT) & 255; R = (size_t)b * RJ + jj; }
        const int c0 = 8 * lane, h = lane >> 3;
        f32x4 ya = *(const f32x4*)(R0 + R * 512 + c0) + *(const f32x4*)(R1 + R * 512 + c0), yb = *(const f32x4*)(R0 + R * 512 + c0 + 4) + *(const f32x4*)(R1 + R * 512 + c0 + 4);
        float s = (ya.x + ya.y + ya.z + ya.w) + (yb.x + yb.y + yb.z + yb.w);
        s = sum8(s);
        const float mean = s * (1.f / 64.f); ya = ya - mean; yb = yb - mean;
        float q = (ya.x * ya.x + ya.y * ya.y + ya.z * ya.z + ya.w * ya.w) + (yb.x * yb.x + yb.y * yb.y + yb.z * yb.z + yb.w * yb.w);
        q = sum8(q);
        const float rs = rsqrtf(q * (1.f / 64.f) + 64e-5f);
        const f32x4 lg0 = *(const f32x4*)(a->in[I_RLNG] + l * 512 + c0), lg1 = *(const f32x4*)(a->in[I_RLNG] + l * 512 + c0 + 4), lb0 = *(const f32x4*)(a->in[I_RLNB] + l * 512 + c0), lb1 = *(const f32x4*)(a->in[I_RLNB] + l * 512 + c0 + 4);
        const float bon = RSC[(size_t)2 * TT * 8 + R * 8 + h];
        const f32x4 v0 = *(const f32x4*)(RW + 7 * AS + R * 512 + c0), v1 = *(const f32x4*)(RW + 7 * AS + R * 512 + c0 + 4), g0 = *(const f32x4*)(RW + 8 * AS + R * 512 + c0), g1 = *(const f32x4*)(RW + 8 * AS + R * 512 + c0 + 4);
        const f32x4 o0 = (ya * rs * lg0 + lb0 + bon * v0) * g0, o1 = (yb * rs * lg1 + lb1 + bon * v1) * g1;
        *(v4u*)(AR + (size_t)row * ACW + c0) = (v4u){pk2(o0.x, o0.y), pk2(o0.z, o0.w), pk2(o1.x, o1.y), pk2(o1.z, o1.w)};
    }
}

__device__ __forceinline__ size_t rwkv_row(int b, int dir, int pos) { const int j = dir ? (pos < LCTX ? (LCTX - 1 - pos) : (RJ + LCTX - 1 - pos)) : pos; return (size_t)b * RJ + j; }
struct RchOps { v2u nt[4], rt[4], kst, tt, art, krt, vm, apt[4], kpt[4]; f32x4 gc[4]; };
__device__ __forceinline__ void rwkv_scan_chunk(KArgs a, int idx, int lane, int wave) {
    if (wave >= 4) return;
    typedef short bf16x4 __attribute__((ext_vector_type(4)));
    unsigned char* ws = a->ws;
    const int b = idx >> 4, dir = (idx >> 3) & 1, h = idx & 7, fr = lane & 15, fq = lane >> 4;
    float* Yo = (float*)(ws + OFF_YRW) + (size_t)dir * TT * 512;
    const unsigned char* base = ws + OFF_RCH + (size_t)((b * 2 + dir) * 8 + h) * 144 * RCH_BYTES;
    auto ld = [&](int c) { RchOps o; const unsigned char* p = base + (size_t)c * RCH_BYTES + lane * 8;
#pragma unroll
        for (int kt = 0; kt < 4; ++kt) { o.nt[kt] = *(const v2u*)(p + RCH_NT + kt * 512); o.rt[kt] = *(const v2u*)(p + RCH_RT + kt * 512); o.apt[kt] = *(const v2u*)(p + RCH_APT + kt * 512); o.kpt[kt] = *(const v2u*)(p + RCH_KPT + kt * 512);
            o.gc[kt] = *(const f32x4*)(base + (size_t)c * RCH_BYTES + RCH_GC + (16 * kt + 4 * fq) * 4); }
        o.kst = *(const v2u*)(p + RCH_KST); o.tt = *(const v2u*)(p + RCH_TT); o.art = *(const v2u*)(p + RCH_ART); o.krt = *(const v2u*)(p + RCH_KRT); o.vm = *(const v2u*)(p + RCH_VM + wave * 512); return o; };
#define MF16(A_, B_, C_) __builtin_amdgcn_mfma_f32_16x16x16bf16_1k(__builtin_bit_cast(bf16x4, A_), __builtin_bit_cast(bf16x4, B_), C_, 0, 0, 0)
    f32x4 S[4];
#pragma unroll
    for (int kt = 0; kt < 4; ++kt) S[kt] = (f32x4){0.f, 0.f, 0.f, 0.f};
    RchOps cur = ld(0), nx1 = ld(1);
    for (int c = 0; c < 144; ++c) {
        RchOps nx2 = nx1; if (c + 2 < 144) nx2 = ld(c + 2);
        v2u Sb[4];
#pragma unroll
        for (int kt = 0; kt < 4; ++kt) Sb[kt] = (v2u){pk2(S[kt][0], S[kt][1]), pk2(S[kt][2], S[kt][3])};
        f32x4 rhs = (f32x4){0.f, 0.f, 0.f, 0.f}, y = rhs;
#pragma unroll
        for (int kt = 0; kt < 4; ++kt) rhs = MF16(cur.nt[kt], Sb[kt], rhs);
        rhs = MF16(cur.kst, cur.vm, rhs);
        const v2u rb = (v2u){pk2(rhs[0], rhs[1]), pk2(rhs[2], rhs[3])};
        const f32x4 u = MF16(cur.tt, rb, ((f32x4){0.f, 0.f, 0.f, 0.f}));
        const v2u ub = (v2u){pk2(u[0], u[1]), pk2(u[2], u[3])};
#pragma unroll
        for (int kt = 0; kt < 4; ++kt) { S[kt] = S[kt] * cur.gc[kt]; S[kt] = MF16(cur.apt[kt], ub, S[kt]); S[kt] = MF16(cur.kpt[kt], cur.vm, S[kt]); }
#pragma unroll
        for (int kt = 0; kt < 4; ++kt) y = MF16(cur.rt[kt], Sb[kt], y);
        y = MF16(cur.art, ub, y); y = MF16(cur.krt, cur.vm, y);
#pragma unroll
        for (int j = 0; j < 4; ++j) { const size_t R = rwkv_row(b, dir, c * 16 + 4 * fq + j); Yo[R * 512 + h * 64 + 16 * wave + fr] = y[j]; }
        cur = nx1; nx1 = nx2;
    }
#undef MF16
}

constexpr int SS_CM = 0, SS_BM = 17408, SS_BST = 34816, SS_XT = 53248, SS_MX = 62464, SS_HB = 71680, SS_CS = 89088, SS_DT = 89344;
__device__ __forceinline__ float bfe(const v4u& v, int i) { const unsigned u = (i < 2) ? v.x : (i < 4) ? v.y : (i < 6) ? v.z : v.w; return (i & 1) ? bfhi(u) : bflo(u); }
__device__ __forceinline__ unsigned short bfraw(const v4u& v, int i) { const unsigned u = (i < 2) ? v.x : (i < 4) ? v.y : (i < 6) ? v.z : v.w; return (unsigned short)((i & 1) ? (u >> 16) : (u & 0xffffu)); }
__device__ __forceinline__ void ssd_scan_fast(KArgs a, int idx, LAS unsigned char* lds, int tid, int lane, int wave) {
    unsigned char* ws = a->ws; const bf16* XBC = (const bf16*)(ws + OFF_XBC); const float* DTA = (const float*)(ws + OFF_DTA);
    const int b = idx / 24, dir = (idx % 24) / 12, h = idx % 12, g = h / 3, q = dir * 12 + h;
    float* Yo = (float*)(ws + OFF_YSSD) + (size_t)dir * TT * 768;
    LAS bf16* Cm = (LAS bf16*)(lds + SS_CM); LAS bf16* Bm = (LAS bf16*)(lds + SS_BM); LAS bf16* BsT = (LAS bf16*)(lds + SS_BST); LAS bf16* XT = (LAS bf16*)(lds + SS_XT);
    LAS bf16* Mx = (LAS bf16*)(lds + SS_MX); LAS bf16* Hb = (LAS bf16*)(lds + SS_HB); LAS float* CS = (LAS float*)(lds + SS_CS); LAS float* DTV = (LAS float*)(lds + SS_DT);
    const int fr = lane & 15, fq = lane >> 4, ss = tid & 63, sc = tid >> 6, tl = wave >> 1, wh = wave & 1;
    { unsigned z = 0u; asm volatile("" : "+v"(z)); for (int i = tid; i < 17408 / 16; i += NTHR) *(LAS v4u*)(lds + SS_HB + i * 16) = (v4u){z, z, z, z}; }
    f32x4 hacc[4];
#pragma unroll
    for (int j = 0; j < 4; ++j) hacc[j] = (f32x4){0.f, 0.f, 0.f, 0.f};
    v4u pc0, pc1, pb0, pb1, px; float pdt = 0.f, pa = 0.f;
    auto issue = [&](int ch) {
        const int tok = ssd_tok(b, dir, ch * 64 + ss); const bf16* row = XBC + (size_t)tok * 1792;
        pc0 = *(const v4u*)(row + 1280 + g * 128 + sc * 8); pc1 = *(const v4u*)(row + 1280 + g * 128 + (sc + 8) * 8);
        pb0 = *(const v4u*)(row + 768 + g * 128 + sc * 8); pb1 = *(const v4u*)(row + 768 + g * 128 + (sc + 8) * 8);
        px = *(const v4u*)(row + h * 64 + sc * 8);
        if (tid < 64) { pdt = DTA[(size_t)tok * 48 + q]; pa = DTA[(size_t)tok * 48 + 24 + q]; }
    };
    issue(0);
    for (int ch = 0; ch < RJ / 64; ++ch) {
        *(LAS v4u*)(Cm + ss * 136 + sc * 8) = pc0; *(LAS v4u*)(Cm + ss * 136 + (sc + 8) * 8) = pc1;
        *(LAS v4u*)(Bm + ss * 136 + sc * 8) = pb0; *(LAS v4u*)(Bm + ss * 136 + (sc + 8) * 8) = pb1;
#pragma unroll
        for (int i = 0; i < 8; ++i) XT[(sc * 8 + i) * 72 + ss] = bfraw(px, i);
        if (tid < 64) { float x = pa;
            x += __int_as_float(__builtin_amdgcn_update_dpp(0, __float_as_int(x), 0x111, 0xf, 0xf, false)); x += __int_as_float(__builtin_amdgcn_update_dpp(0, __float_as_int(x), 0x112, 0xf, 0xf, false));
            x += __int_as_float(__builtin_amdgcn_update_dpp(0, __float_as_int(x), 0x114, 0xf, 0xf, false)); x += __int_as_float(__builtin_amdgcn_update_dpp(0, __float_as_int(x), 0x118, 0xf, 0xf, false));
            x += __int_as_float(__builtin_amdgcn_update_dpp(0, __float_as_int(x), 0x142, 0xa, 0xf, false)); x += __int_as_float(__builtin_amdgcn_update_dpp(0, __float_as_int(x), 0x143, 0xc, 0xf, false));
            CS[tid] = x; DTV[tid] = pdt; }
        __syncthreads();
        const float cl = CS[63];
        { const float scl = DTV[ss] * __expf(cl - CS[ss]);
#pragma unroll
            for (int i = 0; i < 8; ++i) { BsT[(sc * 8 + i) * 72 + ss] = (bf16)f2bf(bfe(pb0, i) * scl); BsT[((sc + 8) * 8 + i) * 72 + ss] = (bf16)f2bf(bfe(pb1, i) * scl); } }
        if (ch + 1 < RJ / 64) issue(ch + 1);
#pragma unroll
        for (int j = 0; j < 2; ++j) { const int tc = wh * 2 + j; f32x4 acc = (f32x4){0.f, 0.f, 0.f, 0.f};
            if (tc <= tl) {
#pragma unroll
                for (int ks = 0; ks < 4; ++ks) { const bf16x8 af = *(const LAS bf16x8*)(Cm + (16 * tl + fr) * 136 + ks * 32 + fq * 8), bf = *(const LAS bf16x8*)(Bm + (16 * tc + fr) * 136 + ks * 32 + fq * 8);
                    acc = __builtin_amdgcn_mfma_f32_16x16x32_bf16(af, bf, acc, 0, 0, 0); } }
            const int s = 16 * tc + fr; const float css = CS[s], dts = DTV[s];
#pragma unroll
            for (int i = 0; i < 4; ++i) { const int l = 16 * tl + 4 * fq + i; const float v = (s <= l) ? acc[i] * __expf(CS[l] - css) * dts : 0.f; Mx[l * 72 + s] = (bf16)f2bf(v); } }
        __syncthreads();
#pragma unroll
        for (int j = 0; j < 2; ++j) { const int tp = wh * 2 + j; f32x4 acc = (f32x4){0.f, 0.f, 0.f, 0.f};
#pragma unroll
            for (int ks = 0; ks < 4; ++ks) { const bf16x8 af = *(const LAS bf16x8*)(Cm + (16 * tl + fr) * 136 + ks * 32 + fq * 8), bf = *(const LAS bf16x8*)(Hb + (16 * tp + fr) * 136 + ks * 32 + fq * 8);
                acc = __builtin_amdgcn_mfma_f32_16x16x32_bf16(af, bf, acc, 0, 0, 0); }
#pragma unroll
            for (int i = 0; i < 4; ++i) acc[i] *= __expf(CS[16 * tl + 4 * fq + i]);
#pragma unroll
            for (int ks = 0; ks < 2; ++ks) { const bf16x8 af = *(const LAS bf16x8*)(Mx + (16 * tl + fr) * 72 + ks * 32 + fq * 8), bf = *(const LAS bf16x8*)(XT + (16 * tp + fr) * 72 + ks * 32 + fq * 8);
                acc = __builtin_amdgcn_mfma_f32_16x16x32_bf16(af, bf, acc, 0, 0, 0); }
#pragma unroll
            for (int i = 0; i < 4; ++i) { const int tok = ssd_tok(b, dir, ch * 64 + 16 * tl + 4 * fq + i); Yo[(size_t)tok * 768 + h * 64 + 16 * tp + fr] = acc[i]; } }
        { const float ecl = __expf(cl);
#pragma unroll
            for (int j = 0; j < 4; ++j) { const int tn = wh * 4 + j; hacc[j] = hacc[j] * ecl;
#pragma unroll
                for (int ks = 0; ks < 2; ++ks) { const bf16x8 af = *(const LAS bf16x8*)(XT + (16 * tl + fr) * 72 + ks * 32 + fq * 8), bf = *(const LAS bf16x8*)(BsT + (16 * tn + fr) * 72 + ks * 32 + fq * 8);
                    hacc[j] = __builtin_amdgcn_mfma_f32_16x16x32_bf16(af, bf, hacc[j], 0, 0, 0); } } }
        __syncthreads();
#pragma unroll
        for (int j = 0; j < 4; ++j) { const int tn = wh * 4 + j;
#pragma unroll
            for (int i = 0; i < 4; ++i) Hb[(16 * tl + 4 * fq + i) * 136 + 16 * tn + fr] = (bf16)f2bf(hacc[j][i]); }
    }
}

constexpr int NPH = 2 + 10 * DEPTH;
#ifndef PROBE_MASK
#define PROBE_MASK 0
#endif
#ifndef PROBE_P0
#define PROBE_P0 0
#endif
#ifndef PROBE_SUB
#define PROBE_SUB 0
#endif
#ifndef PROBE_REPS
#define PROBE_REPS 3
#endif
#define REPS(k) (((PROBE_MASK >> (k)) & 1) ? PROBE_REPS : 1)
constexpr int GATE_LATE = 30;
constexpr int GATE_X = 672, GATE_Z = 192;
#ifndef MK_ONE_LAUNCH
#define MK_ONE_LAUNCH 1
#endif

__global__ void __launch_bounds__(NTHR, 2) fwd(Args a_unused) {
    extern __shared__ __attribute__((aligned(16))) unsigned char lds_raw[];
    LAS unsigned char* lds = (LAS unsigned char*)lds_raw;
    const int bid0 = blockIdx.x, G0 = gridDim.x, wave0 = __builtin_amdgcn_readfirstlane(threadIdx.x >> 6);
#define PH_BG int bid = bid0, G = G0; asm volatile("" : "+s"(bid), "+s"(G));
    volatile LAS unsigned* MISCW = (volatile LAS unsigned*)(lds + MISC_OFF);
    if (threadIdx.x < 32) MISCW[threadIdx.x] = 0u;
    __syncthreads();
    const int ph_lo = kargs()->ph_lo, ph_hi = kargs()->ph_hi;
    const bool multi = (ph_hi - ph_lo) > 1;
    XcdBarrier bar; bar.bar = (unsigned*)(kargs()->ws + OFF_CTL) + CW_BAR; bar.x = 0; bar.st = nullptr; bar.wv = wave0;
    if (multi) bar = xcd_barrier_post((unsigned*)(kargs()->ws + OFF_CTL) + CW_BAR, MISCW + 8, wave0);
#define IN(k) (ph_lo <= (k) && (k) < ph_hi)
#define SEAM(k) do { if (IN(k) && IN((k) + 1)) xcd_barrier(bar); } while (0)

    for (int rep = 0; rep < (PROBE_P0 ? PROBE_REPS : 1); ++rep) {
    if (IN(0)) { PH_BG p0_prologue(kargs(), lds, bid, G, wave0); }
    if (rep + 1 < (PROBE_P0 ? PROBE_REPS : 1)) xcd_barrier(bar); }
    SEAM(0);
    if (IN(1)) { PH_BG KArgs a = kargs(); norm_phase(a, 0, nullptr, a->in[I_NORMG] + 0, nullptr, (const float*)(a->ws + OFF_MODV), bid, G, wave0, TT); }
    SEAM(1);

    for (int l = 0; l < DEPTH; ++l) {
        const int pb = 2 + 10 * l;
#define PH_LOCALS PH_BG KArgs a = kargs(); unsigned char* ws = a->ws; unsigned char* wl = ws + OFF_W + (size_t)l * W_LAYER; bf16* Hb = (bf16*)(ws + OFF_H); (void)wl; (void)Hb; \
        const float* ng = a->in[I_NORMG] + (size_t)l * 4 * DM; const float* mv = (const float*)(ws + OFF_MODV) + (size_t)l * 5 * 12288; (void)ng; (void)mv;
        const bool lastl = (l == DEPTH - 1);
        for (int rep = 0; rep < REPS(0); ++rep) {
        if (IN(pb + 0)) { PH_LOCALS
            __syncthreads();
            pg8::Sched2 S; S.A0 = (const char*)Hb; S.B0 = (const char*)(wl + WO_IN); S.A1 = (const char*)(wl + WO_FFT); S.B1 = (const char*)Hb; S.tstep = (size_t)256 * DM * 2; S.ntk = DM / 64;
            S.t0.init(TT / 256, NU / 256 - GATE_LATE); S.t1.init(4, TT / 256); S.G = G; S.c = bid;
            pg8::EpiIn2 E{pg8::EpiInproj{(bf16*)(ws + OFF_U), (float*)(ws + OFF_MISC), NU}, pg8::EpiBf{0, (bf16*)(ws + OFF_VTL), (bf16*)(ws + OFF_VTC)}};
            pg8::gemm_phase<pg8::EpiIn2, pg8::Sched2, true, true>(lds, DM, S, E, wave0);
        }
        if (rep + 1 < REPS(0)) xcd_barrier(bar); }
        SEAM(pb + 0);
        for (int rep = 0; rep < REPS(1); ++rep) {
        if (IN(pb + 1)) { PH_LOCALS PH_IDS
            __syncthreads();
            if (bid < 64) { pg8::Sched2 S; S.A0 = (const char*)(ws + OFF_DFTL); S.B0 = (const char*)(ws + OFF_VTL); S.A1 = S.A0; S.B1 = S.B0; S.tstep = (size_t)256 * 4096 * 2; S.ntk = 64; S.t0.init(8, 8); S.t1.init(0, 0); S.G = 64; S.c = bid;
                  pg8::EpiBf E{1, (bf16*)(ws + OFF_ACAT), nullptr};
                  pg8::gemm_phase<pg8::EpiBf, pg8::Sched2, true, true>(lds, 4096, S, E, wave0); }
            else if (bid < 72) { pg8::Sched2 S; S.A0 = (const char*)(ws + OFF_DFTC); S.B0 = (const char*)(ws + OFF_VTC); S.A1 = S.A0; S.B1 = S.B0; S.tstep = (size_t)256 * 512 * 2; S.ntk = 8; S.t0.init(1, 8); S.t1.init(0, 0); S.G = 8; S.c = bid - 64;
                  pg8::EpiBf E{2, (bf16*)(ws + OFF_ACAT), nullptr};
                  pg8::gemm_phase<pg8::EpiBf, pg8::Sched2, true, true>(lds, 512, S, E, wave0); }
            __syncthreads();
            {
                unsigned* qctr = (unsigned*)(ws + OFF_CTL) + CW_Q + (l * 4 + rep) * 64;
                volatile LAS unsigned* qslot = (volatile LAS unsigned*)(lds + MISC_OFF) + 16;
                for (;;) {
                    if (tid == 0) qslot[0] = __hip_atomic_fetch_add(qctr, 1u, __ATOMIC_RELAXED, __HIP_MEMORY_SCOPE_AGENT);
                    __syncthreads();
                    const int it = (int)qslot[0];
                    __syncthreads();
                    if (it >= 576 + 288 + 576) break;
                    int ln_i = lane; asm volatile("" : "+v"(ln_i)); const int tid_i = wave * 64 + ln_i;
                    if (it < 576) rwkv_prep_item(a, l, it, lds, tid_i, ln_i, wave);
                    else if (it < 576 + 288) conv_item(a, l, it - 576, lds, tid_i, ln_i, wave);
                    else ssd_prep_item(a, l, it - 576 - 288, tid_i);
                }
            }
        }
        if (rep + 1 < REPS(1)) xcd_barrier(bar); }
        SEAM(pb + 1);
        for (int rep = 0; rep < REPS(2); ++rep) {
        if (IN(pb + 2)) { PH_LOCALS PH_IDS
            __syncthreads();
            if (bid < 64) { if (rep == 0 || PROBE_SUB == 0) rwkv_scan_chunk(a, bid, lane, wave); }
            else if (bid < 160) { if (rep == 0 || PROBE_SUB == 1) ssd_scan_fast(a, bid - 64, lds, tid, lane, wave); }
            __syncthreads();
            if (rep == 0 || PROBE_SUB == 2) {
                pg8::Sched2 S; S.A0 = (const char*)Hb; S.B0 = (const char*)(wl + WO_IN); S.A1 = S.A0; S.B1 = S.B0; S.tstep = (size_t)256 * DM * 2; S.ntk = DM / 64;
                S.t0.init(TT / 256, GATE_LATE); S.t1.init(0, 0); S.pn_off0 = NU / 256 - GATE_LATE;
                if (bid >= 160) { S.G = 96; S.c = bid - 160; S.first = 0; S.limit = GATE_X; }
                else if (bid < 64) { S.G = 64; S.c = bid; S.first = GATE_X; S.limit = GATE_X + GATE_Z; }
                else { S.G = 96; S.c = bid - 64; S.first = GATE_X + GATE_Z; S.limit = 36 * GATE_LATE; }
                pg8::EpiIn2 E{pg8::EpiInproj{(bf16*)(ws + OFF_U), (float*)(ws + OFF_MISC), NU}, pg8::EpiBf{0, (bf16*)(ws + OFF_VTL), (bf16*)(ws + OFF_VTC)}};
                pg8::gemm_phase<pg8::EpiIn2, pg8::Sched2, true, true>(lds, DM, S, E, wave0); }
        }
        if (rep + 1 < REPS(2)) xcd_barrier(bar); }
        SEAM(pb + 2);
        for (int rep = 0; rep < REPS(3); ++rep) {
        if (IN(pb + 3)) { PH_BG post_phase(kargs(), l, bid, G, wave0); }
        if (rep + 1 < REPS(3)) xcd_barrier(bar); }
        SEAM(pb + 3);
        for (int rep = 0; rep < REPS(4); ++rep) {
        if (IN(pb + 4)) { PH_LOCALS
            __syncthreads();
            pg8::Sched2 S; S.A0 = (const char*)(ws + OFF_ACAT); S.B0 = (const char*)(wl + WO_CAT); S.A1 = S.A0; S.B1 = S.B0; S.tstep = (size_t)256 * ACW * 2; S.ntk = ACW / 64;
            S.t0.init(lastl ? TLAT / 256 : TT / 256, DM / 256); S.t1.init(0, 0); S.G = G; S.c = bid;
            pg8::EpiChain E{(const bf16*)(ws + OFF_U) + UGATE, NU, (bf16*)(ws + OFF_M)};
            pg8::gemm_phase<pg8::EpiChain, pg8::Sched2, true, true>(lds, ACW, S, E, wave0);
        }
        if (rep + 1 < REPS(4)) xcd_barrier(bar); }
        SEAM(pb + 4);
        for (int rep = 0; rep < REPS(5); ++rep) {
        if (IN(pb + 5)) { PH_LOCALS
            __syncthreads();
            pg8::SchedSplit S; S.A = (const char*)(ws + OFF_M); S.B = (const char*)(wl + WO_O); S.tstep = (size_t)256 * DM * 2; S.ntk = DM / 64; S.tm.init(32, 8); S.nctx = lastl ? 0 : 256; S.G = G; S.c = bid;
            pg8::EpiF32 E{(float*)(ws + OFF_Y), (float*)(ws + OFF_YC)};
            pg8::gemm_phase<pg8::EpiF32, pg8::SchedSplit, true, true>(lds, DM, S, E, wave0);
        }
        if (rep + 1 < REPS(5)) xcd_barrier(bar); }
        SEAM(pb + 5);
        if (IN(pb + 6)) { PH_LOCALS norm_phase(a, 1, ng + 1 * DM, ng + 2 * DM, mv + 2 * DM, mv + 3 * DM, bid, G, wave0, lastl ? TLAT : TT, !lastl); }
        SEAM(pb + 6);
        for (int rep = 0; rep < REPS(7); ++rep) {
        if (IN(pb + 7)) { PH_LOCALS
            __syncthreads();
            pg8::Sched2 S; S.A0 = (const char*)Hb; S.B0 = (const char*)(wl + WO_UP); S.A1 = S.A0; S.B1 = S.B0; S.tstep = (size_t)256 * DM * 2; S.ntk = DM / 64;
            S.t0.init(lastl ? TLAT / 256 : TT / 256, DFF / 256); S.t1.init(0, 0); S.G = G; S.c = bid;
            pg8::EpiBf E{3, (bf16*)(ws + OFF_HB), nullptr};
            pg8::gemm_phase<pg8::EpiBf, pg8::Sched2, true, true>(lds, DM, S, E, wave0);
        }
        if (rep + 1 < REPS(7)) xcd_barrier(bar); }
        SEAM(pb + 7);
        for (int rep = 0; rep < REPS(8); ++rep) {
        if (IN(pb + 8)) { PH_LOCALS
            __syncthreads();
            pg8::SchedSplit S; S.A = (const char*)(ws + OFF_HB); S.B = (const char*)(wl + WO_DN); S.tstep = (size_t)256 * DFF * 2; S.ntk = DFF / 64; S.tm.init(32, 8); S.nctx = lastl ? 0 : 256; S.G = G; S.c = bid;
            pg8::EpiF32 E{(float*)(ws + OFF_Y), (float*)(ws + OFF_YC)};
            pg8::gemm_phase<pg8::EpiF32, pg8::SchedSplit, true, true>(lds, DFF, S, E, wave0);
        }
        if (rep + 1 < REPS(8)) xcd_barrier(bar); }
        SEAM(pb + 8);
        if (IN(pb + 9)) { PH_LOCALS
            if (!lastl) norm_phase(a, 1, ng + 3 * DM, ng + 4 * DM  , mv + 5 * DM, mv + 5 * 12288  , bid, G, wave0, TT, true);
            else norm_phase(a, 2, ng + 3 * DM, nullptr, mv + 5 * DM, nullptr, bid, G, wave0, TLAT);
        }
        SEAM(pb + 9);
    }
#undef IN
#undef SEAM
}

extern "C" void kernel_launch(void* const* d_in, const int* in_sizes, int n_in, void* d_out, int out_size, void* d_ws, size_t ws_size, hipStream_t stream) {
    static int grid = 0;
    if (grid == 0) {
        if (n_in != N_IN || out_size != TLAT * DM || ws_size < WS_END) { fprintf(stderr, "kernel_launch: unexpected shapes (n_in %d out %d ws %zu); nothing launched\n", n_in, out_size, ws_size); grid = -1; return; }
        int dev = 0, cus = 0;
        if (hipGetDevice(&dev) != hipSuccess || hipDeviceGetAttribute(&cus, hipDeviceAttributeMultiprocessorCount, dev) != hipSuccess) { grid = -1; return; }
        if (hipFuncSetAttribute((const void*)fwd, hipFuncAttributeMaxDynamicSharedMemorySize, LDS_BYTES) != hipSuccess) { fprintf(stderr, "kernel_launch: hipFuncSetAttribute failed\n"); grid = -1; return; }
        int per_cu = 0;
        if (hipOccupancyMaxActiveBlocksPerMultiprocessor(&per_cu, (const void*)fwd, NTHR, LDS_BYTES) != hipSuccess || per_cu < 1) fprintf(stderr, "kernel_launch: occupancy query says %d\n", per_cu);
        (void)hipGetLastError();
        grid = cus;
        if (grid < 232) { fprintf(stderr, "kernel_launch: %d CUs: this kernel's scan phase needs > 160 workgroups\n", grid); grid = -1; return; }
    }
    if (grid < 0) return;
    if (hipMemsetAsync((char*)d_ws + OFF_CTL, 0, CTL_BYTES, stream) != hipSuccess) return;
    Args a{};
    for (int i = 0; i < N_IN; ++i) a.in[i] = (const float*)d_in[i];
    a.out = (float*)d_out; a.ws = (unsigned char*)d_ws;
#if MK_ONE_LAUNCH
    a.ph_lo = 0; a.ph_hi = NPH;
    hipLaunchKernelGGL(fwd, dim3(grid), dim3(NTHR), LDS_BYTES, stream, a);
#else
    for (int p = 0; p < NPH; ++p) { a.ph_lo = p; a.ph_hi = p + 1; hipLaunchKernelGGL(fwd, dim3(grid), dim3(NTHR), LDS_BYTES, stream, a); }
#endif
}
```

Baseline: 7.765 ms.

## Store GEMM outputs as bf16, LDS-stage RWKV scan, vectorize conv, prefetch queue

The main-sequence output of the out-projection and down-projection GEMMs is now written as bf16 with permuted packing instead of f32, and the norm phase reads bf16, which halves that write and read traffic. The RWKV scan chunk now uses waves 4-7 to double-buffer chunk data into LDS for the compute waves. The depthwise conv becomes a register-blocked sliding window over paired channels. The change also vectorizes the weight transpose loads, hoists the RWKV LoRA weight fragments into registers, prefetches the work-queue atomic, and retunes the gate split constants. Rounding the residual-branch outputs to bf16 reduces precision, and holding the hoisted fragments in registers raises register pressure.

```diff
diff --git a/kernel.hip b/kernel.hip
--- a/kernel.hip
+++ b/kernel.hip
@@ -277,19 +277,26 @@
     }
 };
 struct EpiF32 {
-    static constexpr bool PERM = false, AFTER_DRAIN = false, HOOK = false;
-    float* C; float* YC;
+    static constexpr bool PERM = true, AFTER_DRAIN = false, HOOK = false;
+    bf16_t* C; float* YC;
     __device__ __forceinline__ void operator()(const f32x4 (&acc)[2][2][4][2], const Unit& u, int wr, int wc, int fr, int fq) const {
-        const int row0 = u.pm * BM + wr * 64 + fr, col0 = u.pn * BM + wc * 32 + 4 * fq;
-        float* base = u.kind ? (YC + (size_t)(u.kind - 1) * 1024 * 2048 + (size_t)(row0 - 8192) * 2048) : (C + (size_t)row0 * 2048);
-#pragma unroll
-        for (int ai = 0; ai < 2; ++ai)
-#pragma unroll
-            for (int m = 0; m < 4; ++m) { float* rowp = base + (size_t)(ai * HALF + m * 16) * 2048 + col0;
-#pragma unroll
-                for (int bj = 0; bj < 2; ++bj)
-#pragma unroll
-                    for (int n = 0; n < 2; ++n) *(f32x4*)(rowp + bj * HALF + n * 16) = acc[ai][bj][m][n]; }
+        const int row0 = u.pm * BM + wr * 64 + fr, col0 = u.pn * BM + wc * 32 + 8 * fq;
+        if (u.kind == 0) {
+#pragma unroll
+            for (int ai = 0; ai < 2; ++ai)
+#pragma unroll
+                for (int m = 0; m < 4; ++m) { bf16_t* rowp = C + (size_t)(row0 + ai * HALF + m * 16) * 2048 + col0;
+#pragma unroll
+                    for (int bj = 0; bj < 2; ++bj) *(u32x4*)(rowp + bj * HALF) = pack8(acc[ai][bj][m][0], acc[ai][bj][m][1]); }
+        } else {
+            float* base = YC + (size_t)(u.kind - 1) * 1024 * 2048 + (size_t)(row0 - 8192) * 2048 + col0;
+#pragma unroll
+            for (int ai = 0; ai < 2; ++ai)
+#pragma unroll
+                for (int m = 0; m < 4; ++m) { float* rowp = base + (size_t)(ai * HALF + m * 16) * 2048;
+#pragma unroll
+                    for (int bj = 0; bj < 2; ++bj) { *(f32x4*)(rowp + bj * HALF) = acc[ai][bj][m][0]; *(f32x4*)(rowp + bj * HALF + 4) = acc[ai][bj][m][1]; } }
+        }
     }
 };
 struct EpiIn2 {
@@ -383,12 +390,12 @@
 __device__ __forceinline__ int rwkv_tok(int b, int j) { if (j < LCTX) return TLAT + b * LCTX + j; const int s = j - LCTX; return b * LSEQ + (s & 31) * 64 + (s >> 5); }
 
 __device__ __forceinline__ void transpose_item(const float* W, int ldw, int Nsrc, bf16* WT, int k0, int n0, bool mapped, LAS float* scr, int lane, int koff = 0) {
-    const int nn = lane & 31; const int sc = mapped ? inmap(n0 + nn) : (n0 + nn);
-    float v[32];
-#pragma unroll
-    for (int i = 0; i < 32; ++i) { const int kk = 2 * i + (lane >> 5); v[i] = (sc >= 0) ? W[(size_t)(k0 + kk) * Nsrc + sc] : 0.f; }
-#pragma unroll
-    for (int i = 0; i < 32; ++i) { const int kk = 2 * i + (lane >> 5); scr[kk * 33 + nn] = v[i]; }
+    const int n4 = (lane & 7) * 4; const int sc = mapped ? inmap(n0 + n4) : (n0 + n4);
+    f32x4 v[8];
+#pragma unroll
+    for (int i = 0; i < 8; ++i) { const int kk = 8 * i + (lane >> 3); v[i] = (sc >= 0) ? *(const f32x4*)(W + (size_t)(k0 + kk) * Nsrc + sc) : (f32x4){0.f, 0.f, 0.f, 0.f}; }
+#pragma unroll
+    for (int i = 0; i < 8; ++i) { const int kk = 8 * i + (lane >> 3); LAS float* d = scr + kk * 33 + n4; d[0] = v[i].x; d[1] = v[i].y; d[2] = v[i].z; d[3] = v[i].w; }
     LDS_WAIT();
     const int c = lane & 7;
 #pragma unroll
@@ -506,7 +513,7 @@
                                            int bid, int G, const int wave0, int nrows, bool split = false  ) {
     PH_IDS
     unsigned char* ws = a->ws; const int gw = bid * NWAVES + wave, NGW = G * NWAVES;
-    float* X = (float*)(ws + OFF_X); const float* Y = (const float*)(ws + OFF_Y); bf16* H = (bf16*)(ws + OFF_H);
+    float* X = (float*)(ws + OFF_X); const bf16* Y = (const bf16*)(ws + OFF_Y); bf16* H = (bf16*)(ws + OFF_H);
     for (int row = gw; row < nrows; row += NGW) {
         const int mr = row < TLAT ? (row >> 11) : 4;
         f32x4 x[8];
@@ -514,7 +521,7 @@
 #pragma unroll
         for (int j = 0; j < 8; ++j) x[j] = xr[64 * j];
         if (mode != 0) {
-            const f32x4* yr = (const f32x4*)(Y + (size_t)row * DM) + lane; f32x4 y[8]; float ss = 0.f;
+            const v2u* yr = (const v2u*)(Y + (size_t)row * DM) + lane; f32x4 y[8]; float ss = 0.f;
             if (split && row >= TLAT) { const f32x4* yc = (const f32x4*)((const float*)(ws + OFF_YC) + (size_t)(row - TLAT) * DM) + lane;
 #pragma unroll
                 for (int j = 0; j < 8; ++j) { f32x4 t = yc[64 * j];
@@ -523,7 +530,7 @@
                     y[j] = t; } }
             else {
 #pragma unroll
-                for (int j = 0; j < 8; ++j) y[j] = yr[64 * j]; }
+                for (int j = 0; j < 8; ++j) { const v2u t = yr[64 * j]; y[j] = (f32x4){bflo(t.x), bfhi(t.x), bflo(t.y), bfhi(t.y)}; } }
 #pragma unroll
             for (int j = 0; j < 8; ++j) { ss += (y[j].x * y[j].x + y[j].y * y[j].y) + (y[j].z * y[j].z + y[j].w * y[j].w); }
             const float r = rsqrtf(wave_sum(ss) * (1.f / DM) + 1e-6f);
@@ -630,7 +637,14 @@
     LAS float* KP = RP + 16 * RP_PITCH; LAS float* VP = KP + 16 * RP_PITCH;
     LAS bf16* ACT = (LAS bf16*)(lds + 3 * 16 * RP_PITCH * 4);
     const float* mu = a->in[I_RMU] + l * 1856;
-    for (int idx = tid; idx < 16 * 192; idx += NTHR) { const int i = idx / 192, c8 = idx % 192, jj = j0 + i;
+    bf16x8 wfr[10][4];
+    { const bf16* WLT = (const bf16*)(ws + OFF_WLT) + (size_t)l * 512 * 320 + (size_t)(64 * wave + (lane & 15)) * 320 + (lane >> 4) * 8;
+#pragma unroll
+      for (int ks = 0; ks < 10; ++ks)
+#pragma unroll
+          for (int nt = 0; nt < 4; ++nt) wfr[ks][nt] = *(const bf16x8*)(WLT + (size_t)nt * 16 * 320 + ks * 32); }
+#pragma unroll
+    for (int it_ = 0; it_ < 6; ++it_) { const int idx = tid + it_ * NTHR; const int i = idx / 192, c8 = idx % 192, jj = j0 + i;
         const bool hp = isctx ? (jj - 1 >= 0) : (jj - 1 >= LCTX), hn = isctx ? (jj + 1 < LCTX) : (jj + 1 < RJ);
         const v4u c = *(const v4u*)(U + (size_t)rwkv_tok(b, jj) * NU + URKV + c8 * 8);
         v4u p = (v4u){0u, 0u, 0u, 0u}, n = p;
@@ -642,7 +656,8 @@
         x0 = x0 + (0.5f * s0 - x0) * m0; x1 = x1 + (0.5f * s1 - x1) * m1;
         const int ch = c8 * 8, reg = ch >> 9; LAS float* dst = (reg == 0 ? RP : (reg == 1 ? KP : VP)) + i * RP_PITCH + (ch & 511);
         *(LAS f32x4*)dst = x0; *(LAS f32x4*)(dst + 4) = x1; }
-    for (int idx = tid; idx < 16 * 80; idx += NTHR) { const int i = idx / 80, c4 = idx % 80, jj = j0 + i;
+#pragma unroll
+    for (int it_ = 0; it_ < 3; ++it_) { const int idx = tid + it_ * NTHR; if (idx >= 16 * 80) break; const int i = idx / 80, c4 = idx % 80, jj = j0 + i;
         const bool hp = isctx ? (jj - 1 >= 0) : (jj - 1 >= LCTX), hn = isctx ? (jj + 1 < LCTX) : (jj + 1 < RJ);
         f32x4 x = *(const f32x4*)(MISC + (size_t)rwkv_tok(b, jj) * 512 + 64 + c4 * 4); f32x4 p = (f32x4){0.f, 0.f, 0.f, 0.f}, n = p;
         if (hp) p = *(const f32x4*)(MISC + (size_t)rwkv_tok(b, jj - 1) * 512 + 64 + c4 * 4);
@@ -659,13 +674,11 @@
 #pragma unroll
         for (int nt = 0; nt < 4; ++nt) acc[o][nt] = (f32x4){0.f, 0.f, 0.f, 0.f};
     {
-        const bf16* WLT = (const bf16*)(ws + OFF_WLT) + (size_t)l * 512 * 320 + (size_t)(64 * wave + fr) * 320 + fq * 8;
 #pragma unroll
         for (int ks = 0; ks < 10; ++ks) { const int o = ks < 2 ? 0 : (ks < 4 ? 1 : (ks < 6 ? 2 : 3));
             const bf16x8 af = *(const LAS bf16x8*)(ACT + fr * ACT_PITCH + ks * 32 + fq * 8);
 #pragma unroll
-            for (int nt = 0; nt < 4; ++nt) { const bf16x8 bf = *(const bf16x8*)(WLT + (size_t)nt * 16 * 320 + ks * 32);
-                acc[o][nt] = __builtin_amdgcn_mfma_f32_16x16x32_bf16(af, bf, acc[o][nt], 0, 0, 0); } }
+            for (int nt = 0; nt < 4; ++nt) acc[o][nt] = __builtin_amdgcn_mfma_f32_16x16x32_bf16(af, wfr[ks][nt], acc[o][nt], 0, 0, 0); }
     }
     float* RW = (float*)(ws + OFF_RW); constexpr size_t AS = RW_ARR / 4; float* RSC = (float*)(ws + OFF_RSC);
     float w0f[4], w0b[4], a0c[4], kkc[4], kac[4], rkc[4];
@@ -800,15 +813,21 @@
         *(LAS v4u*)(inimg + rr * 512 + c8 * 8) = o; }
     __syncthreads();
     {
-        const int c = tid; float w[31];
-#pragma unroll
-        for (int j = 0; j < 31; ++j) w[j] = a->in[I_CONVW][(size_t)(l * 31 + j) * 512 + c];
-        const float bias = a->in[I_CONVB][l * 512 + c];
-#pragma unroll 2
-        for (int o = 0; o < 32; ++o) { float s = bias;
-#pragma unroll
-            for (int j = 0; j < 31; ++j) s += w[j] * bf2f(inimg[(o + j) * 512 + c]);
-            outimg[o * 512 + c] = s; }
+        const int cp = tid & 255, th = tid >> 8;
+        f32x2 w[31];
+#pragma unroll
+        for (int j = 0; j < 31; ++j) w[j] = *(const f32x2*)(a->in[I_CONVW] + (size_t)(l * 31 + j) * 512 + 2 * cp);
+        const f32x2 bias = *(const f32x2*)(a->in[I_CONVB] + l * 512 + 2 * cp);
+        f32x2 o[16];
+#pragma unroll
+        for (int q = 0; q < 16; ++q) o[q] = bias;
+        const LAS unsigned* ip = (const LAS unsigned*)(inimg + (16 * th) * 512 + 2 * cp);
+#pragma unroll
+        for (int r = 0; r < 46; ++r) { const unsigned u = ip[r * 256]; const f32x2 v = (f32x2){bflo(u), bfhi(u)};
+#pragma unroll
+            for (int q = 0; q < 16; ++q) if (r - q >= 0 && r - q < 31) o[q] += w[r - q] * v; }
+#pragma unroll
+        for (int q = 0; q < 16; ++q) *(LAS f32x2*)(outimg + (16 * th + q) * 512 + 2 * cp) = o[q];
     }
     __syncthreads();
     {
@@ -875,25 +894,31 @@
 
 __device__ __forceinline__ size_t rwkv_row(int b, int dir, int pos) { const int j = dir ? (pos < LCTX ? (LCTX - 1 - pos) : (RJ + LCTX - 1 - pos)) : pos; return (size_t)b * RJ + j; }
 struct RchOps { v2u nt[4], rt[4], kst, tt, art, krt, vm, apt[4], kpt[4]; f32x4 gc[4]; };
-__device__ __forceinline__ void rwkv_scan_chunk(KArgs a, int idx, int lane, int wave) {
-    if (wave >= 4) return;
+__device__ __forceinline__ void rwkv_scan_chunk(KArgs a, int idx, LAS unsigned char* lds, int tid, int lane, int wave) {
     typedef short bf16x4 __attribute__((ext_vector_type(4)));
     unsigned char* ws = a->ws;
     const int b = idx >> 4, dir = (idx >> 3) & 1, h = idx & 7, fr = lane & 15, fq = lane >> 4;
     float* Yo = (float*)(ws + OFF_YRW) + (size_t)dir * TT * 512;
     const unsigned char* base = ws + OFF_RCH + (size_t)((b * 2 + dir) * 8 + h) * 144 * RCH_BYTES;
-    auto ld = [&](int c) { RchOps o; const unsigned char* p = base + (size_t)c * RCH_BYTES + lane * 8;
-#pragma unroll
-        for (int kt = 0; kt < 4; ++kt) { o.nt[kt] = *(const v2u*)(p + RCH_NT + kt * 512); o.rt[kt] = *(const v2u*)(p + RCH_RT + kt * 512); o.apt[kt] = *(const v2u*)(p + RCH_APT + kt * 512); o.kpt[kt] = *(const v2u*)(p + RCH_KPT + kt * 512);
-            o.gc[kt] = *(const f32x4*)(base + (size_t)c * RCH_BYTES + RCH_GC + (16 * kt + 4 * fq) * 4); }
-        o.kst = *(const v2u*)(p + RCH_KST); o.tt = *(const v2u*)(p + RCH_TT); o.art = *(const v2u*)(p + RCH_ART); o.krt = *(const v2u*)(p + RCH_KRT); o.vm = *(const v2u*)(p + RCH_VM + wave * 512); return o; };
+    constexpr int BLK = 4 * RCH_BYTES;
+    const int lt = tid - 256;
+    v4u pre[13];
+    auto issue = [&](int blk) { const v4u* src = (const v4u*)(base + (size_t)blk * BLK);
+#pragma unroll
+        for (int i = 0; i < 13; ++i) { const int e = lt + i * 256; if (e < BLK / 16) pre[i] = src[e]; } };
+    auto commit = [&](int buf) { LAS v4u* dst = (LAS v4u*)(lds + buf * BLK);
+#pragma unroll
+        for (int i = 0; i < 13; ++i) { const int e = lt + i * 256; if (e < BLK / 16) dst[e] = pre[i]; } };
+    auto ld = [&](const LAS unsigned char* p0, int wv) { RchOps o; const LAS unsigned char* p = p0 + lane * 8;
+#pragma unroll
+        for (int kt = 0; kt < 4; ++kt) { o.nt[kt] = *(const LAS v2u*)(p + RCH_NT + kt * 512); o.rt[kt] = *(const LAS v2u*)(p + RCH_RT + kt * 512); o.apt[kt] = *(const LAS v2u*)(p + RCH_APT + kt * 512); o.kpt[kt] = *(const LAS v2u*)(p + RCH_KPT + kt * 512);
+            o.gc[kt] = *(const LAS f32x4*)(p0 + RCH_GC + (16 * kt + 4 * fq) * 4); }
+        o.kst = *(const LAS v2u*)(p + RCH_KST); o.tt = *(const LAS v2u*)(p + RCH_TT); o.art = *(const LAS v2u*)(p + RCH_ART); o.krt = *(const LAS v2u*)(p + RCH_KRT); o.vm = *(const LAS v2u*)(p + RCH_VM + wv * 512); return o; };
 #define MF16(A_, B_, C_) __builtin_amdgcn_mfma_f32_16x16x16bf16_1k(__builtin_bit_cast(bf16x4, A_), __builtin_bit_cast(bf16x4, B_), C_, 0, 0, 0)
     f32x4 S[4];
 #pragma unroll
     for (int kt = 0; kt < 4; ++kt) S[kt] = (f32x4){0.f, 0.f, 0.f, 0.f};
-    RchOps cur = ld(0), nx1 = ld(1);
-    for (int c = 0; c < 144; ++c) {
-        RchOps nx2 = nx1; if (c + 2 < 144) nx2 = ld(c + 2);
+    auto step = [&](const RchOps& cur, int c) {
         v2u Sb[4];
 #pragma unroll
         for (int kt = 0; kt < 4; ++kt) Sb[kt] = (v2u){pk2(S[kt][0], S[kt][1]), pk2(S[kt][2], S[kt][3])};
@@ -911,7 +936,19 @@
         y = MF16(cur.art, ub, y); y = MF16(cur.krt, cur.vm, y);
 #pragma unroll
         for (int j = 0; j < 4; ++j) { const size_t R = rwkv_row(b, dir, c * 16 + 4 * fq + j); Yo[R * 512 + h * 64 + 16 * wave + fr] = y[j]; }
-        cur = nx1; nx1 = nx2;
+    };
+    if (wave >= 4) { issue(0); commit(0); }
+    __syncthreads();
+    for (int blk = 0; blk < 36; ++blk) {
+        if (wave >= 4) { if (blk + 1 < 36) issue(blk + 1); }
+        else { const LAS unsigned char* B = lds + (blk & 1) * BLK;
+            RchOps o0 = ld(B, wave), o1 = ld(B + RCH_BYTES, wave);
+            step(o0, blk * 4 + 0); o0 = ld(B + 2 * RCH_BYTES, wave);
+            step(o1, blk * 4 + 1); o1 = ld(B + 3 * RCH_BYTES, wave);
+            step(o0, blk * 4 + 2);
+            step(o1, blk * 4 + 3); }
+        if (wave >= 4 && blk + 1 < 36) commit((blk + 1) & 1);
+        __syncthreads();
     }
 #undef MF16
 }
@@ -1006,7 +1043,7 @@
 #endif
 #define REPS(k) (((PROBE_MASK >> (k)) & 1) ? PROBE_REPS : 1)
 constexpr int GATE_LATE = 30;
-constexpr int GATE_X = 672, GATE_Z = 192;
+constexpr int GATE_X = 576, GATE_Z = 304;
 #ifndef MK_ONE_LAUNCH
 #define MK_ONE_LAUNCH 1
 #endif
@@ -1051,26 +1088,31 @@
         for (int rep = 0; rep < REPS(1); ++rep) {
         if (IN(pb + 1)) { PH_LOCALS PH_IDS
             __syncthreads();
+            if (rep == 0 || PROBE_SUB == 3 || PROBE_SUB == 7) {
             if (bid < 64) { pg8::Sched2 S; S.A0 = (const char*)(ws + OFF_DFTL); S.B0 = (const char*)(ws + OFF_VTL); S.A1 = S.A0; S.B1 = S.B0; S.tstep = (size_t)256 * 4096 * 2; S.ntk = 64; S.t0.init(8, 8); S.t1.init(0, 0); S.G = 64; S.c = bid;
                   pg8::EpiBf E{1, (bf16*)(ws + OFF_ACAT), nullptr};
                   pg8::gemm_phase<pg8::EpiBf, pg8::Sched2, true, true>(lds, 4096, S, E, wave0); }
             else if (bid < 72) { pg8::Sched2 S; S.A0 = (const char*)(ws + OFF_DFTC); S.B0 = (const char*)(ws + OFF_VTC); S.A1 = S.A0; S.B1 = S.B0; S.tstep = (size_t)256 * 512 * 2; S.ntk = 8; S.t0.init(1, 8); S.t1.init(0, 0); S.G = 8; S.c = bid - 64;
                   pg8::EpiBf E{2, (bf16*)(ws + OFF_ACAT), nullptr};
                   pg8::gemm_phase<pg8::EpiBf, pg8::Sched2, true, true>(lds, 512, S, E, wave0); }
+            }
             __syncthreads();
             {
                 unsigned* qctr = (unsigned*)(ws + OFF_CTL) + CW_Q + (l * 4 + rep) * 64;
                 volatile LAS unsigned* qslot = (volatile LAS unsigned*)(lds + MISC_OFF) + 16;
+                unsigned qnext = 0u; if (tid == 0) qnext = __hip_atomic_fetch_add(qctr, 1u, __ATOMIC_RELAXED, __HIP_MEMORY_SCOPE_AGENT);
                 for (;;) {
-                    if (tid == 0) qslot[0] = __hip_atomic_fetch_add(qctr, 1u, __ATOMIC_RELAXED, __HIP_MEMORY_SCOPE_AGENT);
+                    if (tid == 0) qslot[0] = qnext;
                     __syncthreads();
                     const int it = (int)qslot[0];
                     __syncthreads();
                     if (it >= 576 + 288 + 576) break;
+                    if (tid == 0) qnext = __hip_atomic_fetch_add(qctr, 1u, __ATOMIC_RELAXED, __HIP_MEMORY_SCOPE_AGENT);
                     int ln_i = lane; asm volatile("" : "+v"(ln_i)); const int tid_i = wave * 64 + ln_i;
-                    if (it < 576) rwkv_prep_item(a, l, it, lds, tid_i, ln_i, wave);
-                    else if (it < 576 + 288) conv_item(a, l, it - 576, lds, tid_i, ln_i, wave);
-                    else ssd_prep_item(a, l, it - 576 - 288, tid_i);
+                    const bool pall = (rep == 0 || PROBE_SUB == 7);
+                    if (it < 576) { if (pall || PROBE_SUB == 0) rwkv_prep_item(a, l, it, lds, tid_i, ln_i, wave); }
+                    else if (it < 576 + 288) { if (pall || PROBE_SUB == 2) conv_item(a, l, it - 576, lds, tid_i, ln_i, wave); }
+                    else if (pall || PROBE_SUB == 1) ssd_prep_item(a, l, it - 576 - 288, tid_i);
                 }
             }
         }
@@ -1079,10 +1121,10 @@
         for (int rep = 0; rep < REPS(2); ++rep) {
         if (IN(pb + 2)) { PH_LOCALS PH_IDS
             __syncthreads();
-            if (bid < 64) { if (rep == 0 || PROBE_SUB == 0) rwkv_scan_chunk(a, bid, lane, wave); }
-            else if (bid < 160) { if (rep == 0 || PROBE_SUB == 1) ssd_scan_fast(a, bid - 64, lds, tid, lane, wave); }
+            if (bid < 64) { if (rep == 0 || PROBE_SUB == 0 || PROBE_SUB == 7) rwkv_scan_chunk(a, bid, lds, tid, lane, wave); }
+            else if (bid < 160) { if (rep == 0 || PROBE_SUB == 1 || PROBE_SUB == 7) ssd_scan_fast(a, bid - 64, lds, tid, lane, wave); }
             __syncthreads();
-            if (rep == 0 || PROBE_SUB == 2) {
+            if (rep == 0 || PROBE_SUB == 2 || PROBE_SUB == 7) {
                 pg8::Sched2 S; S.A0 = (const char*)Hb; S.B0 = (const char*)(wl + WO_IN); S.A1 = S.A0; S.B1 = S.B0; S.tstep = (size_t)256 * DM * 2; S.ntk = DM / 64;
                 S.t0.init(TT / 256, GATE_LATE); S.t1.init(0, 0); S.pn_off0 = NU / 256 - GATE_LATE;
                 if (bid >= 160) { S.G = 96; S.c = bid - 160; S.first = 0; S.limit = GATE_X; }
@@ -1111,7 +1153,7 @@
         if (IN(pb + 5)) { PH_LOCALS
             __syncthreads();
             pg8::SchedSplit S; S.A = (const char*)(ws + OFF_M); S.B = (const char*)(wl + WO_O); S.tstep = (size_t)256 * DM * 2; S.ntk = DM / 64; S.tm.init(32, 8); S.nctx = lastl ? 0 : 256; S.G = G; S.c = bid;
-            pg8::EpiF32 E{(float*)(ws + OFF_Y), (float*)(ws + OFF_YC)};
+            pg8::EpiF32 E{(bf16*)(ws + OFF_Y), (float*)(ws + OFF_YC)};
             pg8::gemm_phase<pg8::EpiF32, pg8::SchedSplit, true, true>(lds, DM, S, E, wave0);
         }
         if (rep + 1 < REPS(5)) xcd_barrier(bar); }
@@ -1132,7 +1174,7 @@
         if (IN(pb + 8)) { PH_LOCALS
             __syncthreads();
             pg8::SchedSplit S; S.A = (const char*)(ws + OFF_HB); S.B = (const char*)(wl + WO_DN); S.tstep = (size_t)256 * DFF * 2; S.ntk = DFF / 64; S.tm.init(32, 8); S.nctx = lastl ? 0 : 256; S.G = G; S.c = bid;
-            pg8::EpiF32 E{(float*)(ws + OFF_Y), (float*)(ws + OFF_YC)};
+            pg8::EpiF32 E{(bf16*)(ws + OFF_Y), (float*)(ws + OFF_YC)};
             pg8::gemm_phase<pg8::EpiF32, pg8::SchedSplit, true, true>(lds, DFF, S, E, wave0);
         }
         if (rep + 1 < REPS(8)) xcd_barrier(bar); }
```

After: 7.616 ms. About the same (-1.9%).
